# Kernel optimization log

Measured on AMD Instinct MI355X. Metric: run time of the kernel, lower is better.

The kernel has to match this reference:

```python
"""One inference step of a hybrid autoregressive decoder trunk (DEPTH layers) serving a prompt group and a sample group with the same weights.

Per layer:
  a = RMSNorm(x)*(1+scale1)+shift1                       (adaLN from per-sequence c)
  one combined input projection -> [HGRN2 q,f,i,g | GatedDeltaNet q,k,v,z,beta,a | branch gates a,b]
  HGRN2 branch: gated linear recurrence with state expansion, lower-bounded forget gate, output gate
  GatedDeltaNet branch: causal depthwise conv (width 4) + SiLU on q/k/v, L2-norm q/k, per-head decay, delta rule, gated RMSNorm
  merge = sigmoid(gate_a)*(o_hgrn W_a) + sigmoid(gate_b)*(o_gdn W_b); mix = merge W_o
  x = x + gate1 * RMSNorm(mix)                               (sandwich norm)
  a = RMSNorm(x)*(1+scale2)+shift2; x = x + gate2 * RMSNorm(relu(a W_up)^2 W_down)

Inputs:
  x_prompt (BATCH, SEQ, D_MODEL)            new sequences, positions 0..SEQ-1
  x_sample (DEC_BATCH, DEC_SEQ, D_MODEL)    new tokens at positions PAST_LEN..PAST_LEN+DEC_SEQ-1
  state_hgrn (DEPTH, DEC_BATCH, HG_HEADS, HG_DK, HG_DV)        HGRN2 recurrent state
  state_gdn  (DEPTH, DEC_BATCH, GDN_V_HEADS, GDN_DK, GDN_DV)   gated-delta recurrent state
  cache_conv (DEPTH, DEC_BATCH, CONV_W-1, CONV_CH)             last CONV_W-1 pre-conv q/k/v rows
  c_prompt (BATCH, D_MODEL), c_sample (DEC_BATCH, D_MODEL)     conditioning vectors
  weights with a leading DEPTH axis (lb_logits has DEPTH+1 rows)
Returns the tuple:
  y_prompt (BATCH, SEQ, D_MODEL), y_sample (DEC_BATCH, DEC_SEQ, D_MODEL),
  state_hgrn_prompt (DEPTH, BATCH, HG_HEADS, HG_DK, HG_DV),
  state_gdn_prompt (DEPTH, BATCH, GDN_V_HEADS, GDN_DK, GDN_DV),
  cache_conv_prompt (DEPTH, BATCH, CONV_W-1, CONV_CH),
  state_hgrn_sample (DEPTH, DEC_BATCH, HG_HEADS, HG_DK, HG_DV),
  state_gdn_sample (DEPTH, DEC_BATCH, GDN_V_HEADS, GDN_DK, GDN_DV),
  cache_conv_sample (DEPTH, DEC_BATCH, CONV_W-1, CONV_CH)
"""
import math
import jax
import jax.numpy as jnp
from jax import lax
import numpy as np

D_MODEL = 2048
BATCH = 4
SEQ = 2048
DEPTH = 1
DEC_BATCH = 128
DEC_SEQ = 4

HG_HEADS = 16
HG_DK = 128
HG_DV = 128
HG_CHUNK = 32
GDN_QK_HEADS = 16
GDN_V_HEADS = 32
GDN_DK = 128
GDN_DV = 128
GDN_CHUNK = 64
CONV_W = 4
D_FF = 4 * D_MODEL
NORM_EPS = 1e-6

HG_W = HG_HEADS * HG_DK
HG_VW = HG_HEADS * HG_DV
GDN_QK_W = GDN_QK_HEADS * GDN_DK
GDN_V_W = GDN_V_HEADS * GDN_DV
CONV_CH = 2 * GDN_QK_W + GDN_V_W
GDN_SCALE = GDN_DK ** -0.5
IN_SPLITS = (HG_W, HG_W, HG_VW, HG_VW, GDN_QK_W, GDN_QK_W, GDN_V_W, GDN_V_W, GDN_V_HEADS, GDN_V_HEADS, D_MODEL, D_MODEL)
N_IN = 4 * HG_W + 2 * GDN_QK_W + 2 * GDN_V_W + 2 * GDN_V_HEADS + 2 * D_MODEL


def rmsnorm(x, g):
    x32 = x.astype(jnp.float32)
    return x32 * lax.rsqrt(jnp.mean(x32 * x32, axis=-1, keepdims=True) + NORM_EPS) * g.astype(jnp.float32)


def l2norm(x):
    return x * lax.rsqrt(jnp.sum(x * x, axis=-1, keepdims=True) + NORM_EPS)


def to_chunks(x, C, n):
    B, T = x.shape[0], x.shape[1]
    x = jnp.pad(x, [(0, 0), (0, n * C - T)] + [(0, 0)] * (x.ndim - 2))
    x = x.reshape((B, n, C) + x.shape[2:])
    return jnp.moveaxis(x, (1, 3), (0, 2))


def from_chunks(x, T):
    n, B, H, C, D = x.shape
    x = jnp.moveaxis(x, (0, 2), (1, 3)).reshape(B, n * C, H, D)
    return x[:, :T]


def hgrn2_scan(q, f, inp, S0):
    """HGRN2: S_t = diag(f_t) S_{t-1} + (1-f_t) outer i_t ; o_t = S_t^T q_t (chunkwise, exact per token).
    q, f: (B,T,H,DK); inp: (B,T,H,DV); S0: (B,H,DK,DV)."""
    T = q.shape[1]
    C = min(HG_CHUNK, T)
    n = -(-T // C)
    log_f = jnp.log(f)
    k = 1.0 - f
    qc, gc, kc, ic = [to_chunks(a, C, n) for a in (q, log_f, k, inp)]
    causal = jnp.tril(jnp.ones((C, C), dtype=bool))
    ref = C // 2

    def step(S, xs):
        q_, g_, k_, i_ = xs
        G = jnp.cumsum(g_, axis=2)
        G_ref = G[:, :, ref:ref + 1]
        G_last = G[:, :, C - 1:C]
        A = jnp.einsum('bhtd,bhsd->bhts', q_ * jnp.exp(G - G_ref), k_ * jnp.exp(G_ref - G))
        A = jnp.where(causal, A, 0.0)
        o = (jnp.einsum('bhts,bhsv->bhtv', A, i_)
             + jnp.einsum('bhtd,bhdv->bhtv', q_ * jnp.exp(G), S))
        S = (jnp.exp(G_last[:, :, 0])[..., None] * S
             + jnp.einsum('bhsd,bhsv->bhdv', k_ * jnp.exp(G_last - G), i_))
        return S, o

    S, o = lax.scan(step, S0, (qc, gc, kc, ic))
    return from_chunks(o, T), S


def gdn_scan(q, k, v, log_a, beta, S0):
    """Gated delta rule: S_t = a_t (I - b_t k_t k_t^T) S_{t-1} + b_t k_t v_t^T ; o_t = S_t^T q_t
    (chunkwise WY form, exact per token). q,k: (B,T,H,DK); v: (B,T,H,DV); log_a, beta: (B,T,H)."""
    T = q.shape[1]
    C = min(GDN_CHUNK, T)
    n = -(-T // C)
    qc, kc, vc, gc, bc = [to_chunks(a, C, n) for a in (q, k, v, log_a, beta)]
    incl = jnp.tril(jnp.ones((C, C), dtype=bool))
    strict = jnp.tril(jnp.ones((C, C), dtype=bool), -1)
    eye = jnp.eye(C, dtype=jnp.float32)

    def step(S, xs):
        q_, k_, v_, g_, b_ = xs
        gam = jnp.cumsum(g_, axis=-1)
        L = jnp.exp(jnp.where(incl, gam[..., :, None] - gam[..., None, :], -jnp.inf))
        kb = k_ * b_[..., None]
        A = jnp.where(strict, jnp.einsum('bhtd,bhsd->bhts', kb, k_) * L, 0.0)
        rhs = jnp.concatenate([v_ * b_[..., None], kb * jnp.exp(gam)[..., None]], axis=-1)
        X = lax.linalg.triangular_solve(A + eye, rhs, left_side=True, lower=True, unit_diagonal=True)
        u, w = X[..., :GDN_DV], X[..., GDN_DV:]
        v_new = u - jnp.einsum('bhtd,bhdv->bhtv', w, S)
        attn = jnp.einsum('bhtd,bhsd->bhts', q_, k_) * L
        o = (jnp.einsum('bhtd,bhdv->bhtv', q_ * jnp.exp(gam)[..., None], S)
             + jnp.einsum('bhts,bhsv->bhtv', attn, v_new))
        g_last = gam[..., C - 1:C]
        S = (jnp.exp(g_last)[..., None] * S
             + jnp.einsum('bhsd,bhsv->bhdv', k_ * jnp.exp(g_last - gam)[..., None], v_new))
        return S, o

    S, o = lax.scan(step, S0, (qc, kc, vc, gc, bc))
    return from_chunks(o, T), S


def token_mixer(a, conv_buf, s_hg, s_gdn, lb, w_in, conv_w, A_log, dt_bias,
                hg_norm_g, gdn_norm_g, w_out_hg, w_out_gdn, w_o):
    B, T, _ = a.shape
    f32 = jnp.float32
    proj = jnp.matmul(a, w_in).astype(f32)
    offsets = [int(o) for o in np.cumsum(IN_SPLITS)[:-1]]
    hq, hf, hi, hg, gq, gk, gv, gz, gb, ga, gate_a, gate_b = jnp.split(proj, offsets, axis=-1)

    q_h = jax.nn.silu(hq).reshape(B, T, HG_HEADS, HG_DK)
    f_h = (lb + (1.0 - lb) * jax.nn.sigmoid(hf)).reshape(B, T, HG_HEADS, HG_DK)
    i_h = hi.reshape(B, T, HG_HEADS, HG_DV)
    o_hg, s_hg_new = hgrn2_scan(q_h, f_h, i_h, s_hg.astype(f32))
    o_hg = (rmsnorm(o_hg, hg_norm_g) * jax.nn.silu(hg.reshape(B, T, HG_HEADS, HG_DV))).reshape(B, T, HG_VW)

    u = jnp.concatenate([gq, gk, gv], axis=-1)
    ucat = jnp.concatenate([conv_buf.astype(f32), u], axis=1)
    cw = conv_w.astype(f32)
    conv = cw[0] * ucat[:, 0:T]
    for j in range(1, CONV_W):
        conv = conv + cw[j] * ucat[:, j:j + T]
    conv_buf_new = ucat[:, T:]
    conv = jax.nn.silu(conv)
    cq, ck, cv = jnp.split(conv, [GDN_QK_W, 2 * GDN_QK_W], axis=-1)
    rep = GDN_V_HEADS // GDN_QK_HEADS
    q_g = jnp.repeat(l2norm(cq.reshape(B, T, GDN_QK_HEADS, GDN_DK)), rep, axis=2) * GDN_SCALE
    k_g = jnp.repeat(l2norm(ck.reshape(B, T, GDN_QK_HEADS, GDN_DK)), rep, axis=2)
    v_g = cv.reshape(B, T, GDN_V_HEADS, GDN_DV)
    beta = jax.nn.sigmoid(gb)
    log_a = -jnp.exp(A_log.astype(f32)) * jax.nn.softplus(ga + dt_bias.astype(f32))
    o_gdn, s_gdn_new = gdn_scan(q_g, k_g, v_g, log_a, beta, s_gdn.astype(f32))
    o_gdn = (rmsnorm(o_gdn, gdn_norm_g) * jax.nn.silu(gz.reshape(B, T, GDN_V_HEADS, GDN_DV))).reshape(B, T, GDN_V_W)

    merged = (jax.nn.sigmoid(gate_a) * jnp.matmul(o_hg, w_out_hg)
              + jax.nn.sigmoid(gate_b) * jnp.matmul(o_gdn, w_out_gdn))
    return jnp.matmul(merged, w_o), conv_buf_new, s_hg_new, s_gdn_new


def run_trunk(x, c, conv_buf, st_hg, st_gdn, lb_logits, w_ada, b_ada, norm_g, w_in, conv_w,
              A_log, dt_bias, hg_norm_g, gdn_norm_g, w_out_hg, w_out_gdn, w_o, w_up, w_down):
    f32 = jnp.float32
    lbs = jnp.cumsum(jax.nn.softmax(lb_logits.astype(f32), axis=0), axis=0)
    h = x.astype(f32)
    cs = jax.nn.silu(c.astype(f32))
    new_conv, new_hg, new_gdn = [], [], []
    for l in range(DEPTH):
        mod = jnp.matmul(cs, w_ada[l]) + b_ada[l]
        sh1, sc1, g1, sh2, sc2, g2 = [m[:, None, :] for m in jnp.split(mod, 6, axis=-1)]
        a = rmsnorm(h, norm_g[l, 0]) * (1.0 + sc1) + sh1
        mix, cb, shg, sgd = token_mixer(a, conv_buf[l], st_hg[l], st_gdn[l], lbs[l], w_in[l], conv_w[l],
                                        A_log[l], dt_bias[l], hg_norm_g[l], gdn_norm_g[l],
                                        w_out_hg[l], w_out_gdn[l], w_o[l])
        h = h + g1 * rmsnorm(mix, norm_g[l, 1])
        a = rmsnorm(h, norm_g[l, 2]) * (1.0 + sc2) + sh2
        ff = jnp.matmul(jnp.square(jax.nn.relu(jnp.matmul(a, w_up[l]))), w_down[l])
        h = h + g2 * rmsnorm(ff, norm_g[l, 3])
        new_conv.append(cb)
        new_hg.append(shg)
        new_gdn.append(sgd)
    return h.astype(x.dtype), jnp.stack(new_conv), jnp.stack(new_hg), jnp.stack(new_gdn)


def setup_inputs(seed: int = 0) -> dict:
    key = jax.random.key(seed)
    ks = jax.random.split(key, 24)
    f32 = jnp.float32

    def nrm(k, shape, scale):
        return jax.random.normal(k, shape, f32) * scale

    dt = jnp.exp(jax.random.uniform(ks[14], (DEPTH, GDN_V_HEADS), f32, math.log(1e-3), math.log(1e-1)))
    return {
        "x_prompt": nrm(ks[0], (BATCH, SEQ, D_MODEL), 1.0),
        "x_sample": nrm(ks[1], (DEC_BATCH, DEC_SEQ, D_MODEL), 1.0),
        "state_hgrn": nrm(ks[2], (DEPTH, DEC_BATCH, HG_HEADS, HG_DK, HG_DV), 0.5),
        "state_gdn": nrm(ks[3], (DEPTH, DEC_BATCH, GDN_V_HEADS, GDN_DK, GDN_DV), 0.1),
        "cache_conv": nrm(ks[4], (DEPTH, DEC_BATCH, CONV_W - 1, CONV_CH), 1.0),
        "c_prompt": nrm(ks[5], (BATCH, D_MODEL), 1.0),
        "c_sample": nrm(ks[6], (DEC_BATCH, D_MODEL), 1.0),
        "lb_logits": nrm(ks[7], (DEPTH + 1, HG_W), 0.1),
        "w_ada": nrm(ks[8], (DEPTH, D_MODEL, 6 * D_MODEL), 0.5 * D_MODEL ** -0.5),
        "b_ada": nrm(ks[9], (DEPTH, 6 * D_MODEL), 0.02),
        "norm_g": 1.0 + nrm(ks[10], (DEPTH, 4, D_MODEL), 0.02),
        "w_in": nrm(ks[11], (DEPTH, D_MODEL, N_IN), D_MODEL ** -0.5),
        "conv_w": nrm(ks[12], (DEPTH, CONV_W, CONV_CH), CONV_W ** -0.5),
        "A_log": jnp.log(jax.random.uniform(ks[13], (DEPTH, GDN_V_HEADS), f32, 1.0, 16.0)),
        "dt_bias": dt + jnp.log(-jnp.expm1(-dt)),
        "hg_norm_g": 1.0 + nrm(ks[15], (DEPTH, HG_DV), 0.02),
        "gdn_norm_g": 1.0 + nrm(ks[16], (DEPTH, GDN_DV), 0.02),
        "w_out_hg": nrm(ks[17], (DEPTH, HG_VW, D_MODEL), HG_VW ** -0.5),
        "w_out_gdn": nrm(ks[18], (DEPTH, GDN_V_W, D_MODEL), GDN_V_W ** -0.5),
        "w_o": nrm(ks[19], (DEPTH, D_MODEL, D_MODEL), D_MODEL ** -0.5),
        "w_up": nrm(ks[20], (DEPTH, D_MODEL, D_FF), D_MODEL ** -0.5),
        "w_down": nrm(ks[21], (DEPTH, D_FF, D_MODEL), D_FF ** -0.5),
    }


def reference(x_prompt, x_sample, state_hgrn, state_gdn, cache_conv, c_prompt, c_sample,
              lb_logits, w_ada, b_ada, norm_g, w_in, conv_w, A_log, dt_bias, hg_norm_g, gdn_norm_g,
              w_out_hg, w_out_gdn, w_o, w_up, w_down):
    sdt = state_hgrn.dtype
    zero_conv = jnp.zeros((DEPTH, BATCH, CONV_W - 1, CONV_CH), cache_conv.dtype)
    zero_hg = jnp.zeros((DEPTH, BATCH, HG_HEADS, HG_DK, HG_DV), sdt)
    zero_gdn = jnp.zeros((DEPTH, BATCH, GDN_V_HEADS, GDN_DK, GDN_DV), state_gdn.dtype)
    y_prompt, conv_p, hg_p, gdn_p = run_trunk(
        x_prompt, c_prompt, zero_conv, zero_hg, zero_gdn, lb_logits, w_ada, b_ada, norm_g, w_in, conv_w,
        A_log, dt_bias, hg_norm_g, gdn_norm_g, w_out_hg, w_out_gdn, w_o, w_up, w_down)
    y_sample, conv_s, hg_s, gdn_s = run_trunk(
        x_sample, c_sample, cache_conv, state_hgrn, state_gdn, lb_logits, w_ada, b_ada, norm_g, w_in, conv_w,
        A_log, dt_bias, hg_norm_g, gdn_norm_g, w_out_hg, w_out_gdn, w_o, w_up, w_down)
    return (y_prompt, y_sample,
            hg_p.astype(sdt), gdn_p.astype(state_gdn.dtype), conv_p.astype(cache_conv.dtype),
            hg_s.astype(sdt), gdn_s.astype(state_gdn.dtype), conv_s.astype(cache_conv.dtype))
```

## Files before the change

kernel.hip:

```cpp
#include <hip/hip_runtime.h>
#include <hip/hip_cooperative_groups.h>
#include <cstdio>
#include <cstdint>
namespace cg = cooperative_groups;
__device__ __forceinline__ int lane_id_() { int l; asm volatile("v_mbcnt_lo_u32_b32 %0, -1, 0\n\tv_mbcnt_hi_u32_b32 %0, -1, %0" : "=v"(l)); return l; }
namespace pg8 {
#define PG8_LAS __attribute__((address_space(3)))
typedef unsigned short bf16_t;
typedef short bf16x8 __attribute__((ext_vector_type(8)));
typedef float f32x4 __attribute__((ext_vector_type(4)));
typedef unsigned u32x4 __attribute__((ext_vector_type(4)));
constexpr int BM = 256, BK = 64, HALF = 128, HTB = HALF * BK * 2  , STAGE_BYTES = 8 * HTB, NXCD = 8, WGM = 8;

__host__ __device__ __forceinline__ int lds_byte(int r, int c) { const int st = (r >> 4) * 2 + (c >> 5), rr = r & 15, cc = c & 31, ob = rr * 64 + cc * 2; return st * 1024 + (ob ^ (((ob >> 9) & 1) << 5)); }
__host__ __device__ __forceinline__ void stage_rc(int b, int& R, int& C) { const int st = b / 1024, sb = b % 1024, swz = sb ^ (((sb >> 9) & 1) << 5); R = (st >> 1) * 16 + swz / 64; C = (st & 1) * 32 + (swz % 64) / 2; }
__host__ __device__ __forceinline__ int perm32(int rho) { const int n = rho >> 4, i = rho & 15; return 8 * (i >> 2) + 4 * n + (i & 3); }

struct Unit { int pm, pn; };
struct Gemm { const bf16_t* A; const bf16_t* Bt; int lda, ldb, K; };

struct StaticOrder {
    int nM, nN, nwg, G, c;
    __host__ __device__ void init(int M, int N, int G_, int c_) { nM = M / BM; nN = N / BM; nwg = nM * nN; G = G_; c = c_; }
    __host__ __device__ bool next(int i, Unit& u) const {
        const long L = (long)i * G + c; if (L >= nwg) return false;
        int wgid = (int)L; { const int q = nwg / NXCD, r = nwg % NXCD, xcd = wgid % NXCD, off = wgid / NXCD; wgid = (xcd < r ? xcd * (q + 1) : r * (q + 1) + (xcd - r) * q) + off; }
        const int nig = WGM * nN, gid = wgid / nig, fm = gid * WGM, gsz = (nM - fm) < WGM ? (nM - fm) : WGM;
        u.pm = fm + ((wgid % nig) % gsz); u.pn = (wgid % nig) / gsz; return true;
    }
    __device__ __forceinline__ void a_ready(const Unit&) const {}
    __device__ __forceinline__ void done(const Unit&) const {}
};

__device__ __forceinline__ unsigned cvt_pk_bf16(float lo, float hi) { unsigned r; asm volatile("v_cvt_pk_bf16_f32 %0, %1, %2" : "=v"(r) : "v"(lo), "v"(hi)); return r; }

template <class Epi, class Sched, bool ALIGN_EPI = false, bool SP2 = false>
__device__ __forceinline__ void gemm_phase(PG8_LAS unsigned char* lds, const Gemm g, const Sched& S, const Epi& E, int wid_in) {
    const int wid = wid_in, lane = lane_id_(), tid = wid * 64 + lane, wr = wid >> 2, wc = wid & 3, fr = lane & 15, fq = lane >> 4;
    const int K = g.K, nt = K / BK;
    unsigned voffA[2], voffB[2];
#pragma unroll
    for (int i = 0; i < 2; ++i) { int R, C; stage_rc(tid * 16 + i * 8192, R, C); const int Rb = Epi::PERM ? ((R & ~31) + perm32(R & 31)) : R;
        voffA[i] = (unsigned)(R * g.lda + C) * 2u; voffB[i] = (unsigned)(Rb * g.ldb + C) * 2u; }
    const size_t kstep = (size_t)(BK * 2);
    const size_t hstepA = (size_t)HALF * g.lda * 2, hstepB = (size_t)HALF * g.ldb * 2;
    const size_t tstepA = 2 * hstepA, tstepB = 2 * hstepB;
    const unsigned ldsw = (unsigned)wid * 1024u;
    const int aoff = lds_byte(wr * 64 + fr, fq * 8), boff = lds_byte(wc * 32 + fr, fq * 8);
#define PG8_SA(b, h) (((b) * 2 + (h)) * HTB)
#define PG8_SB(b, h) ((4 + (b) * 2 + (h)) * HTB)
#define PG8_STAGE(bufoff, gbase, voff) do { _Pragma("unroll") for (int _i = 0; _i < 2; ++_i) \
        __builtin_amdgcn_global_load_lds((const unsigned*)((const char*)(gbase) + (voff)[_i]), (PG8_LAS unsigned*)(lds + (bufoff) + ldsw + _i * 8192), 16, 0, 0); } while (0)
#define PG8_LDA(dst, b, h) do { _Pragma("unroll") for (int m = 0; m < 4; ++m) _Pragma("unroll") for (int k = 0; k < 2; ++k) dst[m][k] = *(const PG8_LAS bf16x8*)(lds + PG8_SA(b, h) + aoff + m * 2048 + k * 1024); } while (0)
#define PG8_LDB(dst, b, h) do { _Pragma("unroll") for (int n = 0; n < 2; ++n) _Pragma("unroll") for (int k = 0; k < 2; ++k) dst[n][k] = *(const PG8_LAS bf16x8*)(lds + PG8_SB(b, h) + boff + n * 2048 + k * 1024); } while (0)
#define PG8_MMA(ai, bj, At, Bt) do { __builtin_amdgcn_s_setprio(1); _Pragma("unroll") for (int m = 0; m < 4; ++m) _Pragma("unroll") for (int n = 0; n < 2; ++n) _Pragma("unroll") for (int k = 0; k < 2; ++k) \
        acc[ai][bj][m][n] = __builtin_amdgcn_mfma_f32_16x16x32_bf16(Bt[n][k], At[m][k], acc[ai][bj][m][n], 0, 0, 0); __builtin_amdgcn_s_setprio(0); } while (0)
#define PG8_WAIT_V(n) asm volatile("s_waitcnt vmcnt(" #n ")" ::: "memory")
#define PG8_WAIT_L(n) asm volatile("s_waitcnt lgkmcnt(" #n ")" ::: "memory")
#define PG8_BAR __builtin_amdgcn_s_barrier()
#define PG8_SCHED __builtin_amdgcn_sched_barrier(0)
    Unit cur, nxt; int ui = 0;
    if (!S.next(0, cur)) return;
    f32x4 acc[2][2][4][2];
#pragma unroll
    for (int a = 0; a < 2; ++a)
#pragma unroll
        for (int b = 0; b < 2; ++b)
#pragma unroll
            for (int m = 0; m < 4; ++m)
#pragma unroll
                for (int n = 0; n < 2; ++n) acc[a][b][m][n] = (f32x4){0.f, 0.f, 0.f, 0.f};
    bf16x8 At[4][2], B0[2][2], B1[2][2];
    const char* cA = (const char*)g.A + (size_t)cur.pm * tstepA; const char* cB = (const char*)g.Bt + (size_t)cur.pn * tstepB;
    S.a_ready(cur);
    if constexpr (SP2) {
        PG8_STAGE(PG8_SB(0, 0), cB, voffB); PG8_STAGE(PG8_SB(0, 1), cB + hstepB, voffB); PG8_STAGE(PG8_SA(0, 0), cA, voffA); PG8_STAGE(PG8_SA(0, 1), cA + hstepA, voffA);
        if (wr == 1) PG8_BAR;
        PG8_WAIT_V(2); PG8_BAR;
        PG8_STAGE(PG8_SB(1, 0), cB + kstep, voffB); PG8_STAGE(PG8_SA(1, 0), cA + kstep, voffA); PG8_STAGE(PG8_SB(1, 1), cB + hstepB + kstep, voffB);
        PG8_WAIT_V(6); PG8_BAR;
    } else {
        PG8_STAGE(PG8_SB(0, 0), cB, voffB); PG8_STAGE(PG8_SA(0, 0), cA, voffA); PG8_STAGE(PG8_SB(0, 1), cB + hstepB, voffB); PG8_STAGE(PG8_SA(0, 1), cA + hstepA, voffA);
        if (wr == 1) PG8_BAR;
        PG8_WAIT_V(4); PG8_BAR;
        PG8_STAGE(PG8_SB(1, 0), cB + kstep, voffB); PG8_STAGE(PG8_SA(1, 0), cA + kstep, voffA); PG8_STAGE(PG8_SB(1, 1), cB + hstepB + kstep, voffB);
        PG8_WAIT_V(6); PG8_BAR;
    }
    for (;;) {
        const bool has_next = S.next(ui + 1, nxt);
        const char* nA = has_next ? (const char*)g.A + (size_t)nxt.pm * tstepA : cA; const char* nB = has_next ? (const char*)g.Bt + (size_t)nxt.pn * tstepB : cB;
        for (int t = 0; t < nt; t += 2) {
            const bool last = (t == nt - 2);
            const char* a1 = cA + (size_t)(t + 1) * kstep;
            const char* a2 = last ? nA : cA + (size_t)(t + 2) * kstep; const char* b2 = last ? nB : cB + (size_t)(t + 2) * kstep;
            const char* a3 = a2 + kstep; const char* b3 = b2 + kstep;
            if (last && has_next) S.a_ready(nxt);
            if constexpr (SP2) {
            PG8_LDB(B0, 0, 0); PG8_LDB(B1, 0, 1); PG8_SCHED; PG8_LDA(At, 0, 0); PG8_STAGE(PG8_SA(1, 1), a1 + hstepA, voffA);
            PG8_WAIT_V(8); PG8_WAIT_L(0); PG8_BAR; PG8_MMA(0, 0, At, B0); PG8_MMA(0, 1, At, B1); PG8_BAR; PG8_SCHED;
            PG8_LDA(At, 0, 1); PG8_STAGE(PG8_SB(0, 0), b2, voffB); PG8_STAGE(PG8_SB(0, 1), b2 + hstepB, voffB); PG8_STAGE(PG8_SA(0, 0), a2, voffA);
            PG8_WAIT_V(8); PG8_WAIT_L(0); PG8_BAR; PG8_MMA(1, 0, At, B0); PG8_MMA(1, 1, At, B1); PG8_BAR; PG8_SCHED;
            PG8_LDB(B0, 1, 0); PG8_LDB(B1, 1, 1); PG8_SCHED; PG8_LDA(At, 1, 0); PG8_STAGE(PG8_SA(0, 1), a2 + hstepA, voffA);
            PG8_WAIT_V(8); PG8_WAIT_L(0); PG8_BAR; PG8_MMA(0, 0, At, B0); PG8_MMA(0, 1, At, B1); PG8_BAR; PG8_SCHED;
            PG8_LDA(At, 1, 1); PG8_STAGE(PG8_SB(1, 0), b3, voffB); PG8_STAGE(PG8_SB(1, 1), b3 + hstepB, voffB); PG8_STAGE(PG8_SA(1, 0), a3, voffA);
            PG8_WAIT_V(8); PG8_WAIT_L(0); PG8_BAR; PG8_MMA(1, 0, At, B0); PG8_MMA(1, 1, At, B1); PG8_BAR; PG8_SCHED;
            } else {
            PG8_LDB(B0, 0, 0); PG8_SCHED; PG8_LDA(At, 0, 0); PG8_STAGE(PG8_SA(1, 1), a1 + hstepA, voffA);
            PG8_WAIT_L(8); PG8_BAR; PG8_WAIT_L(0); PG8_MMA(0, 0, At, B0); PG8_BAR; PG8_SCHED;
            PG8_LDB(B1, 0, 1); PG8_STAGE(PG8_SB(0, 0), b2, voffB);
            PG8_BAR; PG8_WAIT_L(0); PG8_MMA(0, 1, At, B1); PG8_BAR;
            PG8_LDA(At, 0, 1); PG8_STAGE(PG8_SA(0, 0), a2, voffA);
            PG8_BAR; PG8_WAIT_L(0); PG8_MMA(1, 0, At, B0); PG8_BAR; PG8_SCHED;
            PG8_STAGE(PG8_SB(0, 1), b2 + hstepB, voffB);
            PG8_WAIT_V(6); PG8_BAR; PG8_MMA(1, 1, At, B1); PG8_BAR;
            PG8_LDB(B0, 1, 0); PG8_SCHED; PG8_LDA(At, 1, 0); PG8_STAGE(PG8_SA(0, 1), a2 + hstepA, voffA);
            PG8_WAIT_L(8); PG8_BAR; PG8_WAIT_L(0); PG8_MMA(0, 0, At, B0); PG8_BAR; PG8_SCHED;
            PG8_LDB(B1, 1, 1); PG8_STAGE(PG8_SB(1, 0), b3, voffB);
            PG8_BAR; PG8_WAIT_L(0); PG8_MMA(0, 1, At, B1); PG8_BAR;
            PG8_LDA(At, 1, 1); PG8_STAGE(PG8_SA(1, 0), a3, voffA);
            PG8_BAR; PG8_WAIT_L(0); PG8_MMA(1, 0, At, B0); PG8_BAR; PG8_SCHED;
            PG8_STAGE(PG8_SB(1, 1), b3 + hstepB, voffB);
            PG8_WAIT_V(6); PG8_BAR; PG8_MMA(1, 1, At, B1); PG8_BAR;
            }
        }
        if constexpr (ALIGN_EPI) { if (wr == 0) PG8_BAR; }
        if constexpr (!Epi::AFTER_DRAIN) { E(acc, cur, wr, wc, fr, fq); S.done(cur); }
        if (!has_next) break;
#pragma unroll
        for (int a = 0; a < 2; ++a)
#pragma unroll
            for (int b = 0; b < 2; ++b)
#pragma unroll
                for (int m = 0; m < 4; ++m)
#pragma unroll
                    for (int n = 0; n < 2; ++n) acc[a][b][m][n] = (f32x4){0.f, 0.f, 0.f, 0.f};
        cur = nxt; cA = nA; cB = nB; ++ui;
        if constexpr (ALIGN_EPI) { if (wr == 1) PG8_BAR; }
    }
    PG8_WAIT_V(0);
    if constexpr (!ALIGN_EPI) { if (wr == 0) PG8_BAR; }
    PG8_BAR;
    if constexpr (Epi::AFTER_DRAIN) { E.fused(acc, cur, wr, wc, fr, fq, lds, wid, lane); S.done(cur); }
#undef PG8_SA
#undef PG8_SB
#undef PG8_STAGE
#undef PG8_LDA
#undef PG8_LDB
#undef PG8_MMA
#undef PG8_WAIT_V
#undef PG8_WAIT_L
#undef PG8_BAR
#undef PG8_SCHED
}
}


#define LAS __attribute__((address_space(3)))
typedef unsigned short bf16;
typedef float f32x4 __attribute__((ext_vector_type(4)));
typedef float f32x2 __attribute__((ext_vector_type(2)));
typedef short bf16x8 __attribute__((ext_vector_type(8)));
typedef unsigned u32x4 __attribute__((ext_vector_type(4)));
typedef unsigned u32x2 __attribute__((ext_vector_type(2)));

constexpr int NWAVES = 8, NTHREADS = 512;
constexpr int DM = 2048, MROWS = 8704, NPROMPT = 8192, NSEQ = 132, SEQ = 2048, DSEQ = 4;
constexpr int N_IN = 24640, N_INP = 24832, CONVCH = 8192, DFF = 8192, NADA = 12288;
constexpr float EPS = 1e-6f;
constexpr int LDS_BYTES = 147456;

enum { I_XP = 0, I_XS, I_SHG, I_SGD, I_CC, I_CP, I_CS, I_LB, I_WADA, I_BADA, I_NG, I_WIN, I_CW, I_ALOG, I_DTB, I_HGN, I_GDN, I_WOHG, I_WOGD, I_WO, I_WUP, I_WDN };
constexpr size_t O_Y = 0, O_HGP = 17825792, O_GDP = 18874368, O_CCP = 20971520, O_HGS = 21069824, O_GDS = 54624256, O_CCS = 121733120, O_END = 124878848;
constexpr size_t MiB = 1u << 20;
constexpr size_t WS_MOD = 1 * MiB, WS_BTOUT = 8 * MiB, WS_BTO = 32 * MiB, WS_BTUP = 40 * MiB, WS_BTDN = 72 * MiB, WS_BTIN = 104 * MiB, WS_A1 = 201 * MiB;
constexpr size_t WS_QHP = 235 * MiB, WS_FP = 267 * MiB, WS_IP = 331 * MiB, WS_UP = 363 * MiB, WS_GH = 491 * MiB, WS_GZ = 525 * MiB, WS_SA = 593 * MiB, WS_SB = 627 * MiB, WS_BL = 661 * MiB;
constexpr size_t WS_QHS = 664 * MiB, WS_FS = 666 * MiB, WS_IS = 670 * MiB, WS_US = 672 * MiB;
constexpr size_t WS_GREC = 680 * MiB, WS_HREC = 104 * MiB, WS_UCS = 218 * MiB, WS_O16 = 235 * MiB;
constexpr size_t WS_OA = 363 * MiB, WS_T1 = 680 * MiB, WS_MG = 748 * MiB, WS_MIX = 782 * MiB, WS_H = 850 * MiB, WS_U2 = 235 * MiB, WS_FF = 782 * MiB;
constexpr size_t WS_END = 970 * MiB;

__device__ __forceinline__ unsigned f2bf(float f) { unsigned u = __float_as_uint(f); return (u + 0x7fffu + ((u >> 16) & 1u)) >> 16; }
typedef float f32x2c_t __attribute__((ext_vector_type(2))); typedef __bf16 bf16x2c_t __attribute__((ext_vector_type(2)));
__device__ __forceinline__ unsigned pk2(float lo, float hi) { f32x2c_t v = {lo, hi}; bf16x2c_t b = __builtin_convertvector(v, bf16x2c_t); return __builtin_bit_cast(unsigned, b); }
__device__ __forceinline__ float bf2f(unsigned h) { return __uint_as_float(h << 16); }
__device__ __forceinline__ float bflo(unsigned w) { return __uint_as_float(w << 16); }
__device__ __forceinline__ float bfhi(unsigned w) { return __uint_as_float(w & 0xffff0000u); }
__device__ __forceinline__ float sigmoidf_(float x) { return __builtin_amdgcn_rcpf(1.0f + __expf(-x)); }
__device__ __forceinline__ float siluf_(float x) { return x * sigmoidf_(x); }
__device__ __forceinline__ float wave_sum(float v) {
#pragma unroll
    for (int o = 1; o < 64; o <<= 1) v += __shfl_xor(v, o);
    return v;
}
__device__ __forceinline__ float wave_sum_sw(float v) {
    v += __builtin_bit_cast(float, __builtin_amdgcn_ds_swizzle(__builtin_bit_cast(int, v), (1 << 10) | 0x1f));
    v += __builtin_bit_cast(float, __builtin_amdgcn_ds_swizzle(__builtin_bit_cast(int, v), (2 << 10) | 0x1f));
    v += __builtin_bit_cast(float, __builtin_amdgcn_ds_swizzle(__builtin_bit_cast(int, v), (4 << 10) | 0x1f));
    v += __builtin_bit_cast(float, __builtin_amdgcn_ds_swizzle(__builtin_bit_cast(int, v), (8 << 10) | 0x1f));
    v += __builtin_bit_cast(float, __builtin_amdgcn_ds_swizzle(__builtin_bit_cast(int, v), (16 << 10) | 0x1f));
    return __builtin_bit_cast(float, __builtin_amdgcn_readlane(__builtin_bit_cast(int, v), 0)) + __builtin_bit_cast(float, __builtin_amdgcn_readlane(__builtin_bit_cast(int, v), 32));
}
#define LDS_WAIT() asm volatile("s_waitcnt lgkmcnt(0)" ::: "memory")

struct Args { const float* in[22]; float* out; unsigned char* ws; int ph_lo, ph_hi; };
typedef __attribute__((address_space(4))) const unsigned char* kargp_t;
struct PA {
    kargp_t kp;
    static __device__ __forceinline__ PA get() { PA p; p.kp = (kargp_t)__builtin_amdgcn_kernarg_segment_ptr(); asm volatile("" : "+s"(p.kp)); return p; }
    __device__ __forceinline__ const float* in(int i) const { typedef const float* cfp; return ((__attribute__((address_space(4))) const cfp*)kp)[i]; }
    __device__ __forceinline__ float* out() const { typedef float* fp; return *((__attribute__((address_space(4))) const fp*)(kp + 176)); }
    __device__ __forceinline__ unsigned char* ws() const { typedef unsigned char* up; return *((__attribute__((address_space(4))) const up*)(kp + 184)); }
    __device__ __forceinline__ int ph_lo() const { return *((__attribute__((address_space(4))) const int*)(kp + 192)); }
    __device__ __forceinline__ int ph_hi() const { return *((__attribute__((address_space(4))) const int*)(kp + 196)); }
};
static_assert(sizeof(Args) == 200, "Args layout");
__device__ __forceinline__ bool ph_in(int k) { const PA p = PA::get(); return p.ph_lo() <= k && k < p.ph_hi(); }

template <int MODE> __device__ __forceinline__ float actf(float v) {
    if (MODE == 1) return siluf_(v);
    if (MODE == 2) return sigmoidf_(v);
    if (MODE == 3) { const float r = fmaxf(v, 0.f); return r * r; }
    return v;
}
template <int MODE> __device__ __forceinline__ void tile_store_bf16(const f32x4 (&acc)[2][2][4][2], bf16* base, int ld, int row0, int col0) {
#pragma unroll
    for (int ai = 0; ai < 2; ++ai)
#pragma unroll
        for (int m = 0; m < 4; ++m) {
            bf16* rowp = base + (size_t)(row0 + ai * 128 + m * 16) * ld + col0;
#pragma unroll
            for (int bj = 0; bj < 2; ++bj) {
                const f32x4 v0 = acc[ai][bj][m][0], v1 = acc[ai][bj][m][1];
                u32x4 w;
                w.x = pk2(actf<MODE>(v0[0]), actf<MODE>(v0[1])); w.y = pk2(actf<MODE>(v0[2]), actf<MODE>(v0[3]));
                w.z = pk2(actf<MODE>(v1[0]), actf<MODE>(v1[1])); w.w = pk2(actf<MODE>(v1[2]), actf<MODE>(v1[3]));
                *(u32x4*)(rowp + bj * 128) = w;
            }
        }
}
__device__ __forceinline__ void tile_store_f32(const f32x4 (&acc)[2][2][4][2], float* base, int ld, int row0, int col0) {
#pragma unroll
    for (int ai = 0; ai < 2; ++ai)
#pragma unroll
        for (int m = 0; m < 4; ++m) {
            float* rowp = base + (size_t)(row0 + ai * 128 + m * 16) * ld + col0;
#pragma unroll
            for (int bj = 0; bj < 2; ++bj) { *(f32x4*)(rowp + bj * 128) = acc[ai][bj][m][0]; *(f32x4*)(rowp + bj * 128 + 4) = acc[ai][bj][m][1]; }
        }
}

struct EpiIn {
    static constexpr bool PERM = true, AFTER_DRAIN = false;
    unsigned char* ws; const float *lbl, *alog, *dtb;
    __device__ __forceinline__ void operator()(const f32x4 (&acc)[2][2][4][2], const pg8::Unit& u, int wr, int wc, int fr, int fq) const {
        const int pn = u.pn, row0 = u.pm * 256 + wr * 64 + fr, cl = wc * 32 + 8 * fq;
        const bool smp = u.pm >= 32; const int rowq = smp ? row0 - NPROMPT : row0;
        if (pn >= 8 && pn < 16) {
            const int c0 = (pn - 8) * 256 + cl;
            float lb[2][8];
#pragma unroll
            for (int bj = 0; bj < 2; ++bj)
#pragma unroll
                for (int j = 0; j < 8; ++j) { const int c = c0 + bj * 128 + j; lb[bj][j] = sigmoidf_(lbl[c] - lbl[2048 + c]); }
#pragma unroll
            for (int ai = 0; ai < 2; ++ai)
#pragma unroll
                for (int m = 0; m < 4; ++m) {
                    float* rowp = (float*)(ws + (smp ? WS_FS : WS_FP)) + (size_t)(rowq + ai * 128 + m * 16) * 2048 + c0;
#pragma unroll
                    for (int bj = 0; bj < 2; ++bj) {
                        const f32x4 v0 = acc[ai][bj][m][0], v1 = acc[ai][bj][m][1]; f32x4 o0, o1;
#pragma unroll
                        for (int j = 0; j < 4; ++j) { o0[j] = lb[bj][j] + (1.f - lb[bj][j]) * sigmoidf_(v0[j]); o1[j] = lb[bj][4 + j] + (1.f - lb[bj][4 + j]) * sigmoidf_(v1[j]); }
                        *(f32x4*)(rowp + bj * 128) = o0; *(f32x4*)(rowp + bj * 128 + 4) = o1;
                    }
                }
            return;
        }
        if (pn == 96) {
            if (wc < 2) {
#pragma unroll
                for (int ai = 0; ai < 2; ++ai)
#pragma unroll
                    for (int m = 0; m < 4; ++m) {
                        float* rowp = (float*)(ws + WS_BL) + (size_t)(row0 + ai * 128 + m * 16) * 64 + cl;
                        const f32x4 v0 = acc[ai][0][m][0], v1 = acc[ai][0][m][1]; f32x4 o0, o1;
#pragma unroll
                        for (int j = 0; j < 4; ++j) {
                            if (wc == 0) { o0[j] = sigmoidf_(v0[j]); o1[j] = sigmoidf_(v1[j]); }
                            else { const int h0 = 8 * fq + j, h1 = 8 * fq + 4 + j; const float x0 = v0[j] + dtb[h0], x1 = v1[j] + dtb[h1];
                                   o0[j] = -expf(alog[h0]) * (fmaxf(x0, 0.f) + log1pf(expf(-fabsf(x0)))); o1[j] = -expf(alog[h1]) * (fmaxf(x1, 0.f) + log1pf(expf(-fabsf(x1)))); }
                        }
                        *(f32x4*)(rowp) = o0; *(f32x4*)(rowp + 4) = o1;
                    }
            }
            return;
        }
        size_t boff; int ld, c0, mode, rowb = row0;
        if (pn < 8)       { boff = smp ? WS_QHS : WS_QHP; ld = 2048; c0 = pn * 256; mode = 1; rowb = rowq; }
        else if (pn < 24) { boff = smp ? WS_IS : WS_IP;   ld = 2048; c0 = (pn - 16) * 256; mode = 0; rowb = rowq; }
        else if (pn < 32) { boff = WS_GH; ld = 2048; c0 = (pn - 24) * 256; mode = 1; }
        else if (pn < 64) { boff = smp ? WS_US : WS_UP;   ld = 8192; c0 = (pn - 32) * 256; mode = 0; rowb = rowq; }
        else if (pn < 80) { boff = WS_GZ; ld = 4096; c0 = (pn - 64) * 256; mode = 1; }
        else if (pn < 88) { boff = WS_SA; ld = 2048; c0 = (pn - 80) * 256; mode = 2; }
        else              { boff = WS_SB; ld = 2048; c0 = (pn - 88) * 256; mode = 2; }
        bf16* base = (bf16*)(ws + boff);
        if (mode == 0) tile_store_bf16<0>(acc, base, ld, rowb, c0 + cl);
        else if (mode == 1) tile_store_bf16<1>(acc, base, ld, rowb, c0 + cl);
        else tile_store_bf16<2>(acc, base, ld, rowb, c0 + cl);
    }
};
struct EpiOut1 {
    static constexpr bool PERM = true, AFTER_DRAIN = false;
    float* T1; const bf16* SA;
    __device__ __forceinline__ void operator()(const f32x4 (&acc)[2][2][4][2], const pg8::Unit& u, int wr, int wc, int fr, int fq) const {
        const int row0 = u.pm * 256 + wr * 64 + fr, c0 = u.pn * 256 + wc * 32 + 8 * fq;
#pragma unroll
        for (int ai = 0; ai < 2; ++ai)
#pragma unroll
            for (int m = 0; m < 4; ++m) {
                const size_t ro = (size_t)(row0 + ai * 128 + m * 16) * 2048 + c0;
#pragma unroll
                for (int bj = 0; bj < 2; ++bj) {
                    const u32x4 s = *(const u32x4*)(SA + ro + bj * 128);
                    const f32x4 v0 = acc[ai][bj][m][0], v1 = acc[ai][bj][m][1];
                    f32x4 o0 = {v0[0] * bflo(s.x), v0[1] * bfhi(s.x), v0[2] * bflo(s.y), v0[3] * bfhi(s.y)};
                    f32x4 o1 = {v1[0] * bflo(s.z), v1[1] * bfhi(s.z), v1[2] * bflo(s.w), v1[3] * bfhi(s.w)};
                    *(f32x4*)(T1 + ro + bj * 128) = o0; *(f32x4*)(T1 + ro + bj * 128 + 4) = o1;
                }
            }
    }
};
struct EpiOut2 {
    static constexpr bool PERM = true, AFTER_DRAIN = false;
    const float* T1; const bf16* SB; bf16* MG;
    __device__ __forceinline__ void operator()(const f32x4 (&acc)[2][2][4][2], const pg8::Unit& u, int wr, int wc, int fr, int fq) const {
        const int row0 = u.pm * 256 + wr * 64 + fr, c0 = u.pn * 256 + wc * 32 + 8 * fq;
#pragma unroll
        for (int ai = 0; ai < 2; ++ai)
#pragma unroll
            for (int m = 0; m < 4; ++m) {
                const size_t ro = (size_t)(row0 + ai * 128 + m * 16) * 2048 + c0;
#pragma unroll
                for (int bj = 0; bj < 2; ++bj) {
                    const u32x4 s = *(const u32x4*)(SB + ro + bj * 128);
                    const f32x4 t0 = *(const f32x4*)(T1 + ro + bj * 128), t1 = *(const f32x4*)(T1 + ro + bj * 128 + 4);
                    const f32x4 v0 = acc[ai][bj][m][0], v1 = acc[ai][bj][m][1];
                    u32x4 w;
                    w.x = pk2(t0[0] + v0[0] * bflo(s.x), t0[1] + v0[1] * bfhi(s.x)); w.y = pk2(t0[2] + v0[2] * bflo(s.y), t0[3] + v0[3] * bfhi(s.y));
                    w.z = pk2(t1[0] + v1[0] * bflo(s.z), t1[1] + v1[1] * bfhi(s.z)); w.w = pk2(t1[2] + v1[2] * bflo(s.w), t1[3] + v1[3] * bfhi(s.w));
                    *(u32x4*)(MG + ro + bj * 128) = w;
                }
            }
    }
};
struct EpiF32 {
    static constexpr bool PERM = true, AFTER_DRAIN = false;
    float* O; int ld;
    __device__ __forceinline__ void operator()(const f32x4 (&acc)[2][2][4][2], const pg8::Unit& u, int wr, int wc, int fr, int fq) const {
        tile_store_f32(acc, O, ld, u.pm * 256 + wr * 64 + fr, u.pn * 256 + wc * 32 + 8 * fq);
    }
};
struct EpiRelu2 {
    static constexpr bool PERM = true, AFTER_DRAIN = false;
    bf16* O; int ld;
    __device__ __forceinline__ void operator()(const f32x4 (&acc)[2][2][4][2], const pg8::Unit& u, int wr, int wc, int fr, int fq) const {
        tile_store_bf16<3>(acc, O, ld, u.pm * 256 + wr * 64 + fr, u.pn * 256 + wc * 32 + 8 * fq);
    }
};

__device__ __forceinline__ void transpose_item(const float* W, int N, bf16* WT, int ldk, int k0, int n0, int nrow0, LAS float* scr, int lane) {
#pragma unroll 8
    for (int i = 0; i < 32; ++i) { const int kk = 2 * i + (lane >> 5); scr[kk * 33 + (lane & 31)] = W[(size_t)(k0 + kk) * N + n0 + (lane & 31)]; }
    LDS_WAIT(); asm volatile("" ::: "memory");
    const int c = lane & 7;
#pragma unroll
    for (int j = 0; j < 4; ++j) { const int n = (lane >> 3) + 8 * j; const LAS float* s = scr + (8 * c) * 33 + n;
        u32x4 o; o.x = pk2(s[0 * 33], s[1 * 33]); o.y = pk2(s[2 * 33], s[3 * 33]); o.z = pk2(s[4 * 33], s[5 * 33]); o.w = pk2(s[6 * 33], s[7 * 33]);
        *(u32x4*)(WT + (size_t)(nrow0 + n) * ldk + k0 + 8 * c) = o; }
    LDS_WAIT(); asm volatile("" ::: "memory");
}
__device__ __forceinline__ void mod_item(const PA& a, LAS unsigned char* lds, int cb, int tid, int wid, int lane) {
    constexpr int AST = 264;
    LAS bf16* As = (LAS bf16*)lds;
    const float* cp = a.in(I_CP); const float* cs = a.in(I_CS); const float* W = a.in(I_WADA); const float* bada = a.in(I_BADA);
    float* mod = (float*)(a.ws() + WS_MOD);
    const int nt = wid & 3, mh = wid >> 2, fr = lane & 15, fq = lane >> 4, n = cb * 64 + nt * 16 + fr;
    f32x4 acc[5];
#pragma unroll
    for (int i = 0; i < 5; ++i) acc[i] = (f32x4){0.f, 0.f, 0.f, 0.f};
    for (int kc = 0; kc < 8; ++kc) {
        __syncthreads();
        for (int e = tid; e < 144 * 64; e += NTHREADS) {
            const int s = e >> 6, q = e & 63; u32x2 w = {0u, 0u};
            if (s < NSEQ) { const float* src = (s < 4 ? cp + (size_t)s * 2048 : cs + (size_t)(s - 4) * 2048) + kc * 256 + q * 4; const f32x4 x = *(const f32x4*)src;
                w.x = pk2(siluf_(x[0]), siluf_(x[1])); w.y = pk2(siluf_(x[2]), siluf_(x[3])); }
            *(LAS u32x2*)(As + s * AST + q * 4) = w;
        }
        __syncthreads();
#pragma unroll 2
        for (int ks = 0; ks < 8; ++ks) {
            const int k0 = kc * 256 + ks * 32 + 8 * fq;
            bf16x8 b;
#pragma unroll
            for (int j = 0; j < 8; ++j) b[j] = (short)f2bf(W[(size_t)(k0 + j) * NADA + n]);
#pragma unroll
            for (int i = 0; i < 5; ++i) {
                const int mt = mh * 5 + i;
                if (mt < 9) { const bf16x8 av = *(const LAS bf16x8*)(As + (mt * 16 + fr) * AST + ks * 32 + 8 * fq);
                    acc[i] = __builtin_amdgcn_mfma_f32_16x16x32_bf16(av, b, acc[i], 0, 0, 0); }
            }
        }
    }
    const float bb = bada[n];
#pragma unroll
    for (int i = 0; i < 5; ++i)
#pragma unroll
        for (int r = 0; r < 4; ++r) { const int s = (mh * 5 + i) * 16 + 4 * fq + r; if (s < NSEQ) mod[(size_t)s * NADA + n] = acc[i][r] + bb; }
}

__device__ __forceinline__ const float* xrow_ptr(const PA& a, int row) { return row < NPROMPT ? a.in(I_XP) + (size_t)row * DM : a.in(I_XS) + (size_t)(row - NPROMPT) * DM; }
__device__ __forceinline__ int seq_of_row(int row) { return row < NPROMPT ? (row >> 11) : 4 + ((row - NPROMPT) >> 2); }

__device__ __forceinline__ float ldg_agent(const float* p) { return __hip_atomic_load(p, __ATOMIC_RELAXED, __HIP_MEMORY_SCOPE_AGENT); }
__device__ __forceinline__ float xhalf_sum(float v) { return v + __shfl_xor(v, 32); }
__device__ __forceinline__ void hgrn_item(const PA& a, LAS float* wl, int b, int h, int quarter, int lane) {
    const bf16* Qh = (const bf16*)(a.ws() + WS_QHS); const float* F = (const float*)(a.ws() + WS_FS); const bf16* Ih = (const bf16*)(a.ws() + WS_IS);
    bf16* O16 = (bf16*)(a.ws() + WS_O16);
    const int c = lane & 31, hh = lane >> 5, dv = quarter * 32 + c;
    const unsigned sidx = (unsigned)((b * 16 + h) * 128 + 64 * hh) * 128u + dv;
    float S[64];
    { const float* s0 = a.in(I_SHG) + sidx;
#pragma unroll
        for (int j = 0; j < 64; ++j) S[j] = s0[j * 128]; }
    LAS float* qs = wl; LAS float* fs = wl + 128;
#pragma unroll 1
    for (int t = 0; t < DSEQ; ++t) {
        const unsigned ro = (unsigned)(b * DSEQ + t) * 2048u + h * 128;
        const float q0 = bf2f(Qh[ro + lane]), q1 = bf2f(Qh[ro + 64 + lane]), f0 = F[ro + lane], f1 = F[ro + 64 + lane], iv = bf2f(Ih[ro + dv]);
        qs[lane] = q0; qs[64 + lane] = q1; fs[lane] = f0; fs[64 + lane] = f1;
        float o0 = 0.f, o1 = 0.f, o2 = 0.f, o3 = 0.f;
#pragma unroll
        for (int j4 = 0; j4 < 16; ++j4) {
            const f32x4 q4 = *(const LAS f32x4*)(qs + 64 * hh + 4 * j4), f4 = *(const LAS f32x4*)(fs + 64 * hh + 4 * j4);
            S[4 * j4 + 0] = fmaf(f4[0], S[4 * j4 + 0] - iv, iv); o0 = fmaf(q4[0], S[4 * j4 + 0], o0);
            S[4 * j4 + 1] = fmaf(f4[1], S[4 * j4 + 1] - iv, iv); o1 = fmaf(q4[1], S[4 * j4 + 1], o1);
            S[4 * j4 + 2] = fmaf(f4[2], S[4 * j4 + 2] - iv, iv); o2 = fmaf(q4[2], S[4 * j4 + 2], o2);
            S[4 * j4 + 3] = fmaf(f4[3], S[4 * j4 + 3] - iv, iv); o3 = fmaf(q4[3], S[4 * j4 + 3], o3);
        }
        const float o = xhalf_sum((o0 + o1) + (o2 + o3));
        if (hh == 0) O16[(unsigned)(NPROMPT + b * DSEQ + t) * 6144u + h * 128 + dv] = (bf16)(pk2(o, 0.f) & 0xffffu);
    }
    float* so = a.out() + O_HGS + sidx;
#pragma unroll
    for (int j = 0; j < 64; ++j) so[j * 128] = S[j];
}
__device__ __forceinline__ void gdn_item(const PA& a, LAS float* wl, int b, int vh, int quarter, int lane) {
    const bf16* UC = (const bf16*)(a.ws() + WS_UCS); const float* BL = (const float*)(a.ws() + WS_BL);
    bf16* O16 = (bf16*)(a.ws() + WS_O16);
    const int c = lane & 31, hh = lane >> 5, dv = quarter * 32 + c, qh = vh >> 1;
    const unsigned sidx = (unsigned)((b * 32 + vh) * 128 + 64 * hh) * 128u + dv;
    float S[64];
    { const float* s0 = a.in(I_SGD) + sidx;
#pragma unroll
        for (int j = 0; j < 64; ++j) S[j] = s0[j * 128]; }
    LAS float* qs = wl; LAS float* ks = wl + 128;
#pragma unroll 1
    for (int t = 0; t < DSEQ; ++t) {
        const unsigned ro = (unsigned)(b * DSEQ + t) * 8192u + qh * 128, rv = (unsigned)(b * DSEQ + t) * 8192u + 4096 + vh * 128, rb = (unsigned)(NPROMPT + b * DSEQ + t) * 64u + vh;
        const float q0 = bf2f(UC[ro + lane]), q1 = bf2f(UC[ro + 64 + lane]), k0 = bf2f(UC[ro + 2048 + lane]), k1 = bf2f(UC[ro + 2048 + 64 + lane]), vv = bf2f(UC[rv + dv]);
        const float beta = ldg_agent(BL + rb), al = __expf(ldg_agent(BL + rb + 32));
        qs[lane] = q0; qs[64 + lane] = q1; ks[lane] = k0; ks[64 + lane] = k1;
        const float qk = wave_sum_sw(q0 * k0 + q1 * k1);
        float c0 = 0.f, c1 = 0.f, c2 = 0.f, c3 = 0.f, o0 = 0.f, o1 = 0.f, o2 = 0.f, o3 = 0.f;
#pragma unroll
        for (int j4 = 0; j4 < 16; ++j4) {
            const f32x4 k4 = *(const LAS f32x4*)(ks + 64 * hh + 4 * j4), q4 = *(const LAS f32x4*)(qs + 64 * hh + 4 * j4);
            c0 = fmaf(k4[0], S[4 * j4 + 0], c0); c1 = fmaf(k4[1], S[4 * j4 + 1], c1); c2 = fmaf(k4[2], S[4 * j4 + 2], c2); c3 = fmaf(k4[3], S[4 * j4 + 3], c3);
            o0 = fmaf(q4[0], S[4 * j4 + 0], o0); o1 = fmaf(q4[1], S[4 * j4 + 1], o1); o2 = fmaf(q4[2], S[4 * j4 + 2], o2); o3 = fmaf(q4[3], S[4 * j4 + 3], o3);
        }
        const float kS = xhalf_sum((c0 + c1) + (c2 + c3)), qS = xhalf_sum((o0 + o1) + (o2 + o3));
        const float dlt = beta * (vv - al * kS);
#pragma unroll
        for (int j4 = 0; j4 < 16; ++j4) {
            const f32x4 k4 = *(const LAS f32x4*)(ks + 64 * hh + 4 * j4);
            S[4 * j4 + 0] = fmaf(k4[0], dlt, al * S[4 * j4 + 0]); S[4 * j4 + 1] = fmaf(k4[1], dlt, al * S[4 * j4 + 1]);
            S[4 * j4 + 2] = fmaf(k4[2], dlt, al * S[4 * j4 + 2]); S[4 * j4 + 3] = fmaf(k4[3], dlt, al * S[4 * j4 + 3]);
        }
        if (hh == 0) O16[(unsigned)(NPROMPT + b * DSEQ + t) * 6144u + 2048 + vh * 128 + dv] = (bf16)(pk2(fmaf(al, qS, qk * dlt), 0.f) & 0xffffu);
    }
    float* so = a.out() + O_GDS + sidx;
#pragma unroll
    for (int j = 0; j < 64; ++j) so[j * 128] = S[j];
}

typedef float f32x16 __attribute__((ext_vector_type(16)));
typedef float f32x2_t __attribute__((ext_vector_type(2))); typedef __bf16 bf16x2_t __attribute__((ext_vector_type(2)));
#define MFMA32(a, b, c) __builtin_amdgcn_mfma_f32_32x32x16_bf16((a), (b), (c), 0, 0, 0)
__device__ __forceinline__ unsigned cvtpk(float lo, float hi) { f32x2_t v = {lo, hi}; bf16x2_t b = __builtin_convertvector(v, bf16x2_t); return __builtin_bit_cast(unsigned, b); }
__device__ __forceinline__ int crow_(int i, int h) { return (i & 3) + 8 * (i >> 2) + 4 * h; }
template <int S> __device__ __forceinline__ bf16x8 pack_acc(const f32x16& x) {
    u32x4 p; p.x = cvtpk(x[8 * S + 0], x[8 * S + 1]); p.y = cvtpk(x[8 * S + 2], x[8 * S + 3]); p.z = cvtpk(x[8 * S + 4], x[8 * S + 5]); p.w = cvtpk(x[8 * S + 6], x[8 * S + 7]);
    return __builtin_bit_cast(bf16x8, p);
}
__device__ __forceinline__ u32x4 afrag_rows(const LAS bf16* img, int stride, int row, int kt, int h) {
    const LAS u32x2* p = (const LAS u32x2*)(img + row * stride + 16 * kt + 4 * h);
    const u32x2 lo = p[0], hi = p[2];
    return (u32x4){lo.x, lo.y, hi.x, hi.y};
}
__device__ __forceinline__ u32x4 afrag_rows_scaled(const LAS bf16* img, int stride, int row, int kt, int h, float sc) {
    const u32x4 w = afrag_rows(img, stride, row, kt, h);
    return (u32x4){cvtpk(bflo(w.x) * sc, bfhi(w.x) * sc), cvtpk(bflo(w.y) * sc, bfhi(w.y) * sc), cvtpk(bflo(w.z) * sc, bfhi(w.z) * sc), cvtpk(bflo(w.w) * sc, bfhi(w.w) * sc)};
}
__device__ __forceinline__ int kidx_(int kt, int h, int j) { return 16 * kt + 8 * (j >> 2) + 4 * h + (j & 3); }

constexpr int GREC_BYTES = 73984;
constexpr int GR_W = 0, GR_Q = 16384, GR_K = 32768, GR_A = 49152, GR_U = 57344, GR_DEC = 73728, GR_IMG = 57344;
constexpr int HREC_BYTES = 57856;
constexpr int HR_Q = 0, HR_K = 16384, HR_A = 32768, HR_I = 40960, HR_DEC = 57344, HR_IMG = 57856;

constexpr int GP_QS = 0, GP_KS = 17408, GP_VS = 34816, GP_BG = 69632, GP_KK = 73728, GP_QK = 90368, GP_AS = 107008, GP_XL = 0, GP_ATT = 73728;
constexpr int GP_ST = 136, GP_XST = 264, GP_AST = 68, GP_KST = 65, GP_TST = 72;
__device__ __forceinline__ void gdn_prep_unit(const PA& a, LAS unsigned char* lds, int u, int tid, int wid, int lane) {
    asm volatile("" : "+v"(tid), "+v"(lane));
    unsigned char* ws = a.ws();
    const int b = u >> 9, qh = (u >> 5) & 15, c = u & 31;
    const bf16* UP = (const bf16*)(ws + WS_UP); const float* BL = (const float*)(ws + WS_BL); const float* cw = a.in(I_CW);
    LAS bf16* QS = (LAS bf16*)(lds + GP_QS); LAS bf16* KS = (LAS bf16*)(lds + GP_KS); LAS bf16* VS = (LAS bf16*)(lds + GP_VS);
    LAS float* BG = (LAS float*)(lds + GP_BG);
    LAS float* KKs = (LAS float*)(lds + GP_KK); LAS float* QKs = (LAS float*)(lds + GP_QK); LAS float* AS = (LAS float*)(lds + GP_AS);
    LAS bf16* XL = (LAS bf16*)(lds + GP_XL); LAS bf16* ATT = (LAS bf16*)(lds + GP_ATT);
    const int row0 = b * SEQ + c * 64;
    unsigned char* rec0 = ws + WS_GREC + (size_t)((b * 32 + 2 * qh) * 32 + c) * GREC_BYTES;
    {
        const int t = tid >> 3, cg = tid & 7;
#pragma unroll
        for (int m = 0; m < 2; ++m) {
            const int ch0 = m * 2048 + qh * 128 + cg * 16;
            float x[16];
#pragma unroll
            for (int e = 0; e < 16; ++e) x[e] = 0.f;
#pragma unroll
            for (int j = 0; j < 4; ++j) {
                const int tt = c * 64 + t - 3 + j;
                if (tt >= 0) {
                    const u32x4* src = (const u32x4*)(UP + (size_t)(row0 + t - 3 + j) * CONVCH + ch0);
                    const u32x4 w0 = src[0], w1 = src[1];
                    const f32x4* wp = (const f32x4*)(cw + (size_t)j * CONVCH + ch0);
                    const f32x4 c0 = wp[0], c1 = wp[1], c2 = wp[2], c3 = wp[3];
                    x[0] = fmaf(c0[0], bflo(w0.x), x[0]); x[1] = fmaf(c0[1], bfhi(w0.x), x[1]); x[2] = fmaf(c0[2], bflo(w0.y), x[2]); x[3] = fmaf(c0[3], bfhi(w0.y), x[3]);
                    x[4] = fmaf(c1[0], bflo(w0.z), x[4]); x[5] = fmaf(c1[1], bfhi(w0.z), x[5]); x[6] = fmaf(c1[2], bflo(w0.w), x[6]); x[7] = fmaf(c1[3], bfhi(w0.w), x[7]);
                    x[8] = fmaf(c2[0], bflo(w1.x), x[8]); x[9] = fmaf(c2[1], bfhi(w1.x), x[9]); x[10] = fmaf(c2[2], bflo(w1.y), x[10]); x[11] = fmaf(c2[3], bfhi(w1.y), x[11]);
                    x[12] = fmaf(c3[0], bflo(w1.z), x[12]); x[13] = fmaf(c3[1], bfhi(w1.z), x[13]); x[14] = fmaf(c3[2], bflo(w1.w), x[14]); x[15] = fmaf(c3[3], bfhi(w1.w), x[15]);
                }
            }
            float ss = 0.f;
#pragma unroll
            for (int e = 0; e < 16; ++e) { x[e] = siluf_(x[e]); ss = fmaf(x[e], x[e], ss); }
            ss += __shfl_xor(ss, 1); ss += __shfl_xor(ss, 2); ss += __shfl_xor(ss, 4);
            float r = rsqrtf(ss + EPS); if (m == 0) r *= 0.08838834764831845f;
            u32x4 o0, o1;
            o0.x = cvtpk(x[0] * r, x[1] * r); o0.y = cvtpk(x[2] * r, x[3] * r); o0.z = cvtpk(x[4] * r, x[5] * r); o0.w = cvtpk(x[6] * r, x[7] * r);
            o1.x = cvtpk(x[8] * r, x[9] * r); o1.y = cvtpk(x[10] * r, x[11] * r); o1.z = cvtpk(x[12] * r, x[13] * r); o1.w = cvtpk(x[14] * r, x[15] * r);
            LAS u32x4* dst = (LAS u32x4*)((m ? KS : QS) + t * GP_ST + cg * 16);
            dst[0] = o0; dst[1] = o1;
            asm volatile("" ::: "memory");
        }
#pragma unroll
        for (int m = 0; m < 2; ++m) {
            const int cl = cg * 32 + m * 16;
            const int ch0 = 4096 + (2 * qh) * 128 + cl;
            float x[16];
#pragma unroll
            for (int e = 0; e < 16; ++e) x[e] = 0.f;
#pragma unroll
            for (int j = 0; j < 4; ++j) {
                const int tt = c * 64 + t - 3 + j;
                if (tt >= 0) {
                    const u32x4* src = (const u32x4*)(UP + (size_t)(row0 + t - 3 + j) * CONVCH + ch0);
                    const u32x4 w0 = src[0], w1 = src[1];
                    const f32x4* wp = (const f32x4*)(cw + (size_t)j * CONVCH + ch0);
                    const f32x4 c0 = wp[0], c1 = wp[1], c2 = wp[2], c3 = wp[3];
                    x[0] = fmaf(c0[0], bflo(w0.x), x[0]); x[1] = fmaf(c0[1], bfhi(w0.x), x[1]); x[2] = fmaf(c0[2], bflo(w0.y), x[2]); x[3] = fmaf(c0[3], bfhi(w0.y), x[3]);
                    x[4] = fmaf(c1[0], bflo(w0.z), x[4]); x[5] = fmaf(c1[1], bfhi(w0.z), x[5]); x[6] = fmaf(c1[2], bflo(w0.w), x[6]); x[7] = fmaf(c1[3], bfhi(w0.w), x[7]);
                    x[8] = fmaf(c2[0], bflo(w1.x), x[8]); x[9] = fmaf(c2[1], bfhi(w1.x), x[9]); x[10] = fmaf(c2[2], bflo(w1.y), x[10]); x[11] = fmaf(c2[3], bfhi(w1.y), x[11]);
                    x[12] = fmaf(c3[0], bflo(w1.z), x[12]); x[13] = fmaf(c3[1], bfhi(w1.z), x[13]); x[14] = fmaf(c3[2], bflo(w1.w), x[14]); x[15] = fmaf(c3[3], bfhi(w1.w), x[15]);
                }
            }
#pragma unroll
            for (int e = 0; e < 16; ++e) x[e] = siluf_(x[e]);
            u32x4 o0, o1;
            o0.x = cvtpk(x[0], x[1]); o0.y = cvtpk(x[2], x[3]); o0.z = cvtpk(x[4], x[5]); o0.w = cvtpk(x[6], x[7]);
            o1.x = cvtpk(x[8], x[9]); o1.y = cvtpk(x[10], x[11]); o1.z = cvtpk(x[12], x[13]); o1.w = cvtpk(x[14], x[15]);
            LAS u32x4* dst = (LAS u32x4*)(VS + (cl >> 7) * (64 * GP_ST) + t * GP_ST + (cl & 127));
            dst[0] = o0; dst[1] = o1;
            asm volatile("" ::: "memory");
        }
        if (tid < 256) { const int vhh = tid >> 7, k = (tid >> 6) & 1, tt = tid & 63;
            BG[k * 128 + vhh * 64 + tt] = BL[(size_t)(row0 + tt) * 64 + k * 32 + 2 * qh + vhh]; }
    }
    __syncthreads(); asm volatile("" : "+v"(tid), "+v"(lane));
    if (wid < 2) {
        float g = BG[128 + wid * 64 + lane];
#pragma unroll
        for (int o = 1; o < 64; o <<= 1) { const float v = __shfl_up(g, o); if (lane >= o) g += v; }
        const float g63 = __shfl(g, 63);
        BG[256 + wid * 64 + lane] = g; BG[384 + wid * 64 + lane] = __expf(g); BG[512 + wid * 64 + lane] = __expf(g63 - g);
        if (lane == 63) *(float*)(rec0 + (size_t)wid * 32 * GREC_BYTES + GR_DEC) = __expf(g63);
    }
    {
        const int m = wid >> 2, rt = (wid >> 1) & 1, ct = wid & 1, r = lane & 31, h = lane >> 5;
        const LAS bf16* Am = (m ? QS : KS) + (32 * rt + r) * GP_ST + 8 * h; const LAS bf16* Bm = KS + (32 * ct + r) * GP_ST + 8 * h;
        f32x16 acc;
#pragma unroll
        for (int i = 0; i < 16; ++i) acc[i] = 0.f;
#pragma unroll
        for (int kt = 0; kt < 8; ++kt) acc = MFMA32(*(const LAS bf16x8*)(Am + 16 * kt), *(const LAS bf16x8*)(Bm + 16 * kt), acc);
        LAS float* dst = (m ? QKs : KKs) + 32 * ct + r;
#pragma unroll
        for (int i = 0; i < 16; ++i) dst[(32 * rt + crow_(i, h)) * GP_KST] = acc[i];
    }
    __syncthreads(); asm volatile("" : "+v"(tid), "+v"(lane));
    float att[16];
    {
        const int vhh = tid >> 8, e = tid & 255;
        const LAS float* bet = BG + vhh * 64; const LAS float* gam = BG + 256 + vhh * 64;
#pragma unroll
        for (int n = 0; n < 16; ++n) {
            const int idx = e + 256 * n, t = idx >> 6, s = idx & 63;
            const float L = (t >= s) ? __expf(gam[t] - gam[s]) : 0.f;
            AS[(vhh * 64 + t) * GP_AST + s] = (t > s) ? bet[t] * KKs[t * GP_KST + s] * L : 0.f;
            att[n] = -QKs[t * GP_KST + s] * L;
        }
#pragma unroll
        for (int n = 0; n < 4; ++n) {
            const int task = tid + 512 * n, vh2 = task >> 10, f = (task >> 6) & 15, l = task & 63, rt = f >> 3, kt = f & 7, r = l & 31, h = l >> 5;
            const u32x4 w = afrag_rows_scaled(QS, GP_ST, 32 * rt + r, kt, h, BG[384 + vh2 * 64 + 32 * rt + r]);
            *(u32x4*)(rec0 + (size_t)vh2 * 32 * GREC_BYTES + GR_Q + (f * 64 + l) * 16) = w;
        }
#pragma unroll
        for (int n = 0; n < 4; ++n) {
            const int task = tid + 512 * n, vh2 = task >> 10, f = (task >> 6) & 15, l = task & 63, dt = f >> 2, ts = f & 3, r = l & 31, h = l >> 5;
            float v[8];
#pragma unroll
            for (int j = 0; j < 8; ++j) { const int tok = kidx_(ts, h, j); v[j] = -bf2f(KS[tok * GP_ST + 32 * dt + r]) * BG[512 + vh2 * 64 + tok]; }
            *(u32x4*)(rec0 + (size_t)vh2 * 32 * GREC_BYTES + GR_K + (f * 64 + l) * 16) = (u32x4){cvtpk(v[0], v[1]), cvtpk(v[2], v[3]), cvtpk(v[4], v[5]), cvtpk(v[6], v[7])};
        }
    }
    __syncthreads(); asm volatile("" : "+v"(tid), "+v"(lane));
    {
        const int vhh = tid >> 8, e = tid & 255;
#pragma unroll
        for (int n = 0; n < 16; ++n) { const int idx = e + 256 * n, t = idx >> 6, s = idx & 63; ATT[(vhh * 64 + t) * GP_TST + s] = (bf16)(cvtpk(att[n], 0.f) & 0xffffu); }
    }
    float X[64];
#pragma unroll
    for (int i = 0; i < 64; ++i) X[i] = 0.f;
    {
        const int vhh = tid >> 8, cc = tid & 255;
        const LAS float* bet = BG + vhh * 64; const LAS float* eg = BG + 384 + vhh * 64;
        const LAS bf16* src = (cc < 128) ? (VS + vhh * (64 * GP_ST) + cc) : (KS + (cc - 128));
        const bool isw = cc >= 128;
#define GDN_SOLVE_QUARTER(QQ) \
        _Pragma("unroll 1") for (int tb = 4 * (QQ); tb < 4 * (QQ) + 4; ++tb) { \
            float rr[4]; \
            _Pragma("unroll") for (int i = 0; i < 4; ++i) { const int t = 4 * tb + i; const float bt = bet[t] * (isw ? eg[t] : 1.f); rr[i] = bf2f(src[t * GP_ST]) * bt; } \
            const LAS float* ar = AS + (vhh * 64 + 4 * tb) * GP_AST; \
            _Pragma("unroll") for (int s4 = 0; s4 < 4 * (QQ) + 4; ++s4) { \
                const f32x4 a0 = *(const LAS f32x4*)(ar + 4 * s4), a1 = *(const LAS f32x4*)(ar + GP_AST + 4 * s4), a2 = *(const LAS f32x4*)(ar + 2 * GP_AST + 4 * s4), a3 = *(const LAS f32x4*)(ar + 3 * GP_AST + 4 * s4); \
                _Pragma("unroll") for (int e = 0; e < 4; ++e) { const float x = X[4 * s4 + e]; rr[0] = fmaf(-a0[e], x, rr[0]); rr[1] = fmaf(-a1[e], x, rr[1]); rr[2] = fmaf(-a2[e], x, rr[2]); rr[3] = fmaf(-a3[e], x, rr[3]); } \
                if ((s4 & 1) == 1) asm volatile("" : "+v"(ar) : "v"(rr[0])); \
            } \
            const f32x4 d1 = *(const LAS f32x4*)(ar + GP_AST + 4 * tb), d2 = *(const LAS f32x4*)(ar + 2 * GP_AST + 4 * tb), d3 = *(const LAS f32x4*)(ar + 3 * GP_AST + 4 * tb); \
            rr[1] = fmaf(-d1[0], rr[0], rr[1]); \
            rr[2] = fmaf(-d2[0], rr[0], rr[2]); rr[2] = fmaf(-d2[1], rr[1], rr[2]); \
            rr[3] = fmaf(-d3[0], rr[0], rr[3]); rr[3] = fmaf(-d3[1], rr[1], rr[3]); rr[3] = fmaf(-d3[2], rr[2], rr[3]); \
            _Pragma("unroll") for (int j = 4 * (QQ); j < 4 * (QQ) + 4; ++j) if (j == tb) { X[4 * j] = rr[0]; X[4 * j + 1] = rr[1]; X[4 * j + 2] = rr[2]; X[4 * j + 3] = rr[3]; } \
        }
        GDN_SOLVE_QUARTER(0) GDN_SOLVE_QUARTER(1) GDN_SOLVE_QUARTER(2) GDN_SOLVE_QUARTER(3)
#undef GDN_SOLVE_QUARTER
    }
    __syncthreads(); asm volatile("" : "+v"(tid), "+v"(lane));
    {
        const int vhh = tid >> 8, cc = tid & 255; const float sg = (cc < 128) ? -1.f : 1.f;
#pragma unroll
        for (int t = 0; t < 64; ++t) XL[(vhh * 64 + t) * GP_XST + cc] = (bf16)(cvtpk(X[t] * sg, 0.f) & 0xffffu);
    }
    __syncthreads(); asm volatile("" : "+v"(tid), "+v"(lane));
    {
#pragma unroll
        for (int n = 0; n < 4; ++n) {
            const int task = tid + 512 * n, vh2 = task >> 10, f = (task >> 6) & 15, l = task & 63, rt = f >> 3, kt = f & 7, r = l & 31, h = l >> 5;
            const u32x4 w = afrag_rows(XL + vh2 * (64 * GP_XST) + 128, GP_XST, 32 * rt + r, kt, h);
            *(u32x4*)(rec0 + (size_t)vh2 * 32 * GREC_BYTES + GR_W + (f * 64 + l) * 16) = w;
        }
#pragma unroll
        for (int n = 0; n < 2; ++n) {
            const int task = tid + 512 * n, vh2 = task >> 9, f = (task >> 6) & 7, l = task & 63, slab = f >> 1, rt = f & 1, r = l & 31, h = l >> 5;
            const LAS bf16* src = XL + (vh2 * 64 + 32 * rt) * GP_XST + 32 * slab + r;
            unsigned w[8];
#pragma unroll
            for (int i2 = 0; i2 < 8; ++i2) w[i2] = (unsigned)src[crow_(2 * i2, h) * GP_XST] | ((unsigned)src[crow_(2 * i2 + 1, h) * GP_XST] << 16);
            u32x4* dst = (u32x4*)(rec0 + (size_t)vh2 * 32 * GREC_BYTES + GR_U + (f * 64 + l) * 32);
            dst[0] = (u32x4){w[0], w[1], w[2], w[3]}; dst[1] = (u32x4){w[4], w[5], w[6], w[7]};
        }
#pragma unroll
        for (int n = 0; n < 2; ++n) {
            const int task = tid + 512 * n, vh2 = task >> 9, f = (task >> 6) & 7, l = task & 63, rt = f >> 2, ts = f & 3, r = l & 31, h = l >> 5;
            const u32x4 w = afrag_rows(ATT + vh2 * (64 * GP_TST), GP_TST, 32 * rt + r, ts, h);
            *(u32x4*)(rec0 + (size_t)vh2 * 32 * GREC_BYTES + GR_A + (f * 64 + l) * 16) = w;
        }
    }
    __syncthreads(); asm volatile("" : "+v"(tid), "+v"(lane));
}

constexpr int HP_QT = 0, HP_KT = 17408, HP_QH = 34816, HP_KH = 52224, HP_IS = 69632, HP_GS = 87040, HP_AT = 90112;
__device__ __forceinline__ void hgrn_prep_unit(const PA& a, LAS unsigned char* lds, int u, int tid, int wid, int lane) {
    asm volatile("" : "+v"(tid), "+v"(lane));
    unsigned char* ws = a.ws();
    const int b = u >> 9, hd = (u >> 5) & 15, c = u & 31;
    const bf16* QhP = (const bf16*)(ws + WS_QHP); const float* FP = (const float*)(ws + WS_FP); const bf16* IP = (const bf16*)(ws + WS_IP);
    LAS bf16* QT = (LAS bf16*)(lds + HP_QT); LAS bf16* KT = (LAS bf16*)(lds + HP_KT); LAS bf16* QH = (LAS bf16*)(lds + HP_QH); LAS bf16* KH = (LAS bf16*)(lds + HP_KH);
    LAS bf16* IS = (LAS bf16*)(lds + HP_IS); LAS float* GS = (LAS float*)(lds + HP_GS); LAS bf16* AT = (LAS bf16*)(lds + HP_AT);
    const int row0 = b * SEQ + c * 64;
    unsigned char* rec = ws + WS_HREC + (size_t)((b * 16 + hd) * 32 + c) * HREC_BYTES;
    {
        const int d = tid & 127, tq = tid >> 7;
        float G[16], qv[16], kv[16];
        const size_t base = (size_t)(row0 + 16 * tq) * 2048 + hd * 128 + d;
        float run = 0.f;
#pragma unroll
        for (int j = 0; j < 16; ++j) { const float f = FP[base + (size_t)j * 2048]; run += __logf(f); G[j] = run; kv[j] = 1.f - f; qv[j] = bf2f(QhP[base + (size_t)j * 2048]);
            IS[(16 * tq + j) * GP_ST + d] = IP[base + (size_t)j * 2048]; }
        GS[256 + tq * 128 + d] = run;
        __syncthreads(); asm volatile("" : "+v"(tid), "+v"(lane));
        float off = 0.f;
#pragma unroll
        for (int q = 0; q < 3; ++q) if (q < tq) off += GS[256 + q * 128 + d];
        if (tq == 2) GS[128 + d] = off + G[0];
        if (tq == 3) { const float g63 = off + G[15]; GS[d] = g63; *(float*)(rec + HR_DEC + d * 4) = __expf(g63); }
        __syncthreads(); asm volatile("" : "+v"(tid), "+v"(lane));
        const float gref = GS[128 + d], g63 = GS[d];
#pragma unroll
        for (int j = 0; j < 16; ++j) {
            const float g = off + G[j]; const int t = 16 * tq + j;
            QT[t * GP_ST + d] = (bf16)(cvtpk(qv[j] * __expf(g - gref), 0.f) & 0xffffu);
            KT[t * GP_ST + d] = (bf16)(cvtpk(kv[j] * __expf(gref - g), 0.f) & 0xffffu);
            QH[t * GP_ST + d] = (bf16)(cvtpk(qv[j] * __expf(g), 0.f) & 0xffffu);
            KH[t * GP_ST + d] = (bf16)(cvtpk(kv[j] * __expf(g63 - g), 0.f) & 0xffffu);
        }
    }
    __syncthreads(); asm volatile("" : "+v"(tid), "+v"(lane));
    if (wid < 4) {
        const int rt = wid >> 1, ct = wid & 1, r = lane & 31, h = lane >> 5;
        const LAS bf16* Am = QT + (32 * rt + r) * GP_ST + 8 * h; const LAS bf16* Bm = KT + (32 * ct + r) * GP_ST + 8 * h;
        f32x16 acc;
#pragma unroll
        for (int i = 0; i < 16; ++i) acc[i] = 0.f;
#pragma unroll
        for (int kt = 0; kt < 8; ++kt) acc = MFMA32(*(const LAS bf16x8*)(Am + 16 * kt), *(const LAS bf16x8*)(Bm + 16 * kt), acc);
#pragma unroll
        for (int i = 0; i < 16; ++i) { const int t = 32 * rt + crow_(i, h), s = 32 * ct + r; AT[t * GP_TST + s] = (bf16)(cvtpk(t >= s ? acc[i] : 0.f, 0.f) & 0xffffu); }
    } else {
        const int t2 = tid - 256;
#pragma unroll
        for (int n = 0; n < 4; ++n) { const int task = t2 + 256 * n, f = task >> 6, l = task & 63, rt = f >> 3, kt = f & 7, r = l & 31, h = l >> 5;
            *(u32x4*)(rec + HR_Q + (f * 64 + l) * 16) = afrag_rows(QH, GP_ST, 32 * rt + r, kt, h); }
    }
    __syncthreads(); asm volatile("" : "+v"(tid), "+v"(lane));
    {
#pragma unroll
        for (int n = 0; n < 2; ++n) {
            const int task = tid + 512 * n, f = task >> 6, l = task & 63, dt = f >> 2, ts = f & 3, r = l & 31, h = l >> 5;
            unsigned short v[8];
#pragma unroll
            for (int j = 0; j < 8; ++j) v[j] = KH[kidx_(ts, h, j) * GP_ST + 32 * dt + r];
            *(u32x4*)(rec + HR_K + (f * 64 + l) * 16) = (u32x4){(unsigned)v[0] | ((unsigned)v[1] << 16), (unsigned)v[2] | ((unsigned)v[3] << 16), (unsigned)v[4] | ((unsigned)v[5] << 16), (unsigned)v[6] | ((unsigned)v[7] << 16)};
        }
#pragma unroll
        for (int n = 0; n < 2; ++n) {
            const int task = tid + 512 * n, f = task >> 6, l = task & 63, slab = f >> 2, ts = f & 3, r = l & 31, h = l >> 5;
            unsigned short v[8];
#pragma unroll
            for (int j = 0; j < 8; ++j) v[j] = IS[kidx_(ts, h, j) * GP_ST + 32 * slab + r];
            *(u32x4*)(rec + HR_I + (f * 64 + l) * 16) = (u32x4){(unsigned)v[0] | ((unsigned)v[1] << 16), (unsigned)v[2] | ((unsigned)v[3] << 16), (unsigned)v[4] | ((unsigned)v[5] << 16), (unsigned)v[6] | ((unsigned)v[7] << 16)};
        }
        {
            const int f = tid >> 6, l = tid & 63, rt = f >> 2, ts = f & 3, r = l & 31, h = l >> 5;
            *(u32x4*)(rec + HR_A + (f * 64 + l) * 16) = afrag_rows(AT, GP_TST, 32 * rt + r, ts, h);
        }
    }
    __syncthreads(); asm volatile("" : "+v"(tid), "+v"(lane));
}

template <int NP> __device__ __forceinline__ void stage_image(LAS unsigned char* lds, const unsigned char* rec, unsigned nbytes, int tid) {
    unsigned off0 = (unsigned)tid * 16u; asm volatile("" : "+v"(off0));
    u32x4 v[NP];
#pragma unroll
    for (int i = 0; i < NP; ++i) { if (i * (NTHREADS * 16) + (NTHREADS * 16) <= (int)nbytes || off0 + i * (NTHREADS * 16) < nbytes) v[i] = *(const u32x4*)(rec + i * (NTHREADS * 16) + off0); }
    __syncthreads();
#pragma unroll
    for (int i = 0; i < NP; ++i) { if (i * (NTHREADS * 16) + (NTHREADS * 16) <= (int)nbytes || off0 + i * (NTHREADS * 16) < nbytes) *(LAS u32x4*)(lds + i * (NTHREADS * 16) + off0) = v[i]; }
    __syncthreads();
}
#define LFRAG(off) (*(const LAS bf16x8*)(lds + (off)))
__device__ __forceinline__ void gdn_seq_block(const PA& a, LAS unsigned char* lds, int u, int tid, int wid, int lane) {
    unsigned char* ws = a.ws();
    const int b = u >> 5, vh = u & 31, slab = wid;
    bf16* O16 = (bf16*)(ws + WS_O16);
    f32x16 S[4];
#pragma unroll
    for (int d = 0; d < 4; ++d)
#pragma unroll
        for (int i = 0; i < 16; ++i) S[d][i] = 0.f;
    for (int c = 0; c < 32; ++c) {
        const unsigned char* rec = ws + WS_GREC + (size_t)((b * 32 + vh) * 32 + c) * GREC_BYTES;
        stage_image<7>(lds, rec, GR_IMG, tid);
        asm volatile("" : "+v"(lane));
        const int r = lane & 31, h = lane >> 5;
        if (wid < 4) {
            const float dec = ldg_agent((const float*)(rec + GR_DEC));
            f32x16 P1[2], P2[2];
#pragma unroll
            for (int rt = 0; rt < 2; ++rt) {
                const u32x4* up = (const u32x4*)(rec + GR_U + ((slab * 2 + rt) * 64 + lane) * 32);
                const u32x4 u0 = up[0], u1 = up[1];
                P1[rt][0] = bflo(u0.x); P1[rt][1] = bfhi(u0.x); P1[rt][2] = bflo(u0.y); P1[rt][3] = bfhi(u0.y); P1[rt][4] = bflo(u0.z); P1[rt][5] = bfhi(u0.z); P1[rt][6] = bflo(u0.w); P1[rt][7] = bfhi(u0.w);
                P1[rt][8] = bflo(u1.x); P1[rt][9] = bfhi(u1.x); P1[rt][10] = bflo(u1.y); P1[rt][11] = bfhi(u1.y); P1[rt][12] = bflo(u1.z); P1[rt][13] = bfhi(u1.z); P1[rt][14] = bflo(u1.w); P1[rt][15] = bfhi(u1.w);
#pragma unroll
                for (int i = 0; i < 16; ++i) P2[rt][i] = 0.f;
            }
#pragma unroll
            for (int d = 0; d < 4; ++d) {
                const bf16x8 b0 = pack_acc<0>(S[d]), b1 = pack_acc<1>(S[d]);
#pragma unroll
                for (int rt = 0; rt < 2; ++rt) {
                    P1[rt] = MFMA32(LFRAG(GR_W + ((rt * 8 + 2 * d) * 64 + lane) * 16), b0, P1[rt]);     P2[rt] = MFMA32(LFRAG(GR_Q + ((rt * 8 + 2 * d) * 64 + lane) * 16), b0, P2[rt]);
                    P1[rt] = MFMA32(LFRAG(GR_W + ((rt * 8 + 2 * d + 1) * 64 + lane) * 16), b1, P1[rt]); P2[rt] = MFMA32(LFRAG(GR_Q + ((rt * 8 + 2 * d + 1) * 64 + lane) * 16), b1, P2[rt]);
                }
                __builtin_amdgcn_sched_barrier(0);
            }
            const bf16x8 bv0 = pack_acc<0>(P1[0]), bv1 = pack_acc<1>(P1[0]), bv2 = pack_acc<0>(P1[1]), bv3 = pack_acc<1>(P1[1]);
#pragma unroll
            for (int rt = 0; rt < 2; ++rt) {
                P2[rt] = MFMA32(LFRAG(GR_A + ((rt * 4 + 0) * 64 + lane) * 16), bv0, P2[rt]); P2[rt] = MFMA32(LFRAG(GR_A + ((rt * 4 + 1) * 64 + lane) * 16), bv1, P2[rt]);
                P2[rt] = MFMA32(LFRAG(GR_A + ((rt * 4 + 2) * 64 + lane) * 16), bv2, P2[rt]); P2[rt] = MFMA32(LFRAG(GR_A + ((rt * 4 + 3) * 64 + lane) * 16), bv3, P2[rt]);
                __builtin_amdgcn_sched_barrier(0);
            }
            {
                bf16* op = O16 + (size_t)(b * SEQ + c * 64) * 6144 + 2048 + vh * 128 + 32 * slab + r;
#pragma unroll
                for (int rt = 0; rt < 2; ++rt)
#pragma unroll
                    for (int i = 0; i < 16; ++i) op[(size_t)(32 * rt + crow_(i, h)) * 6144] = (bf16)(cvtpk(P2[rt][i], 0.f) & 0xffffu);
            }
#pragma unroll
            for (int d = 0; d < 4; ++d) {
#pragma unroll
                for (int i = 0; i < 16; ++i) S[d][i] *= dec;
                S[d] = MFMA32(LFRAG(GR_K + ((d * 4 + 0) * 64 + lane) * 16), bv0, S[d]); S[d] = MFMA32(LFRAG(GR_K + ((d * 4 + 1) * 64 + lane) * 16), bv1, S[d]);
                S[d] = MFMA32(LFRAG(GR_K + ((d * 4 + 2) * 64 + lane) * 16), bv2, S[d]); S[d] = MFMA32(LFRAG(GR_K + ((d * 4 + 3) * 64 + lane) * 16), bv3, S[d]);
                __builtin_amdgcn_sched_barrier(0);
            }
        }
    }
    if (wid < 4) {
        asm volatile("" : "+v"(lane)); const int r = lane & 31, h = lane >> 5;
        float* so = a.out() + O_GDP + (size_t)((b * 32 + vh) * 128) * 128 + 32 * slab + r;
#pragma unroll
        for (int d = 0; d < 4; ++d)
#pragma unroll
            for (int i = 0; i < 16; ++i) so[(size_t)(32 * d + crow_(i, h)) * 128] = S[d][i];
    }
    __syncthreads();
}
__device__ __forceinline__ void hgrn_seq_block(const PA& a, LAS unsigned char* lds, int u, int tid, int wid, int lane) {
    unsigned char* ws = a.ws();
    const int b = u >> 4, hd = u & 15, slab = wid;
    bf16* O16 = (bf16*)(ws + WS_O16);
    f32x16 S[4];
#pragma unroll
    for (int d = 0; d < 4; ++d)
#pragma unroll
        for (int i = 0; i < 16; ++i) S[d][i] = 0.f;
    for (int c = 0; c < 32; ++c) {
        const unsigned char* rec = ws + WS_HREC + (size_t)((b * 16 + hd) * 32 + c) * HREC_BYTES;
        stage_image<8>(lds, rec, HR_IMG, tid);
        asm volatile("" : "+v"(lane));
        const int r = lane & 31, h = lane >> 5;
        if (wid < 4) {
            f32x16 o[2];
#pragma unroll
            for (int rt = 0; rt < 2; ++rt)
#pragma unroll
                for (int i = 0; i < 16; ++i) o[rt][i] = 0.f;
#pragma unroll
            for (int d = 0; d < 4; ++d) {
                const bf16x8 b0 = pack_acc<0>(S[d]), b1 = pack_acc<1>(S[d]);
#pragma unroll
                for (int rt = 0; rt < 2; ++rt) { o[rt] = MFMA32(LFRAG(HR_Q + ((rt * 8 + 2 * d) * 64 + lane) * 16), b0, o[rt]); o[rt] = MFMA32(LFRAG(HR_Q + ((rt * 8 + 2 * d + 1) * 64 + lane) * 16), b1, o[rt]); }
                __builtin_amdgcn_sched_barrier(0);
            }
            const bf16x8 i0 = LFRAG(HR_I + ((slab * 4 + 0) * 64 + lane) * 16), i1 = LFRAG(HR_I + ((slab * 4 + 1) * 64 + lane) * 16), i2 = LFRAG(HR_I + ((slab * 4 + 2) * 64 + lane) * 16), i3 = LFRAG(HR_I + ((slab * 4 + 3) * 64 + lane) * 16);
#pragma unroll
            for (int rt = 0; rt < 2; ++rt) {
                o[rt] = MFMA32(LFRAG(HR_A + ((rt * 4 + 0) * 64 + lane) * 16), i0, o[rt]); o[rt] = MFMA32(LFRAG(HR_A + ((rt * 4 + 1) * 64 + lane) * 16), i1, o[rt]);
                o[rt] = MFMA32(LFRAG(HR_A + ((rt * 4 + 2) * 64 + lane) * 16), i2, o[rt]); o[rt] = MFMA32(LFRAG(HR_A + ((rt * 4 + 3) * 64 + lane) * 16), i3, o[rt]);
                __builtin_amdgcn_sched_barrier(0);
            }
            {
                bf16* op = O16 + (size_t)(b * SEQ + c * 64) * 6144 + hd * 128 + 32 * slab + r;
#pragma unroll
                for (int rt = 0; rt < 2; ++rt)
#pragma unroll
                    for (int i = 0; i < 16; ++i) op[(size_t)(32 * rt + crow_(i, h)) * 6144] = (bf16)(cvtpk(o[rt][i], 0.f) & 0xffffu);
            }
            const LAS float* dec = (const LAS float*)(lds + HR_DEC);
#pragma unroll
            for (int d = 0; d < 4; ++d) {
#pragma unroll
                for (int i4 = 0; i4 < 4; ++i4) { const f32x4 dv = *(const LAS f32x4*)(dec + 32 * d + 8 * i4 + 4 * h);
#pragma unroll
                    for (int e = 0; e < 4; ++e) S[d][4 * i4 + e] *= dv[e]; }
                S[d] = MFMA32(LFRAG(HR_K + ((d * 4 + 0) * 64 + lane) * 16), i0, S[d]); S[d] = MFMA32(LFRAG(HR_K + ((d * 4 + 1) * 64 + lane) * 16), i1, S[d]);
                S[d] = MFMA32(LFRAG(HR_K + ((d * 4 + 2) * 64 + lane) * 16), i2, S[d]); S[d] = MFMA32(LFRAG(HR_K + ((d * 4 + 3) * 64 + lane) * 16), i3, S[d]);
                __builtin_amdgcn_sched_barrier(0);
            }
        }
    }
    if (wid < 4) {
        asm volatile("" : "+v"(lane)); const int r = lane & 31, h = lane >> 5;
        float* so = a.out() + O_HGP + (size_t)((b * 16 + hd) * 128) * 128 + 32 * slab + r;
#pragma unroll
        for (int d = 0; d < 4; ++d)
#pragma unroll
            for (int i = 0; i < 16; ++i) so[(size_t)(32 * d + crow_(i, h)) * 128] = S[d][i];
    }
    __syncthreads();
}

#define XB_TMO      128
#define XB_XCNT(j)  (256  + 64 * (j))
#define XB_XSUB(j)  (1280 + 64 * (j))
#define XB_XGEN(j)  (2304 + 64 * (j))
#define XB_TOP      3328
#define XB_TOPGEN   3392
#define XCD_BAR_WORDS 3456
#define XB_SPIN_CAP (1u << 18)
__device__ __forceinline__ unsigned xb_ld(unsigned* p)              { return __hip_atomic_load(p, __ATOMIC_RELAXED, __HIP_MEMORY_SCOPE_AGENT); }
__device__ __forceinline__ unsigned xb_add(unsigned* p, unsigned v) { return __hip_atomic_fetch_add(p, v, __ATOMIC_RELAXED, __HIP_MEMORY_SCOPE_AGENT); }
__device__ __forceinline__ unsigned xb_xcc_id() { return (unsigned)__builtin_amdgcn_s_getreg((3 << 11) | 20) & 0xFu; }
#define XB_SPIN(cond, bar) do { unsigned _sp = 0; while (cond) { __builtin_amdgcn_s_sleep(1); \
    if ((++_sp & 255u) == 0u) { if (xb_ld(&(bar)[XB_TMO])) break; if (_sp > XB_SPIN_CAP) { atomicAdd(&(bar)[XB_TMO], 1u); break; } } } } while (0)
__device__ __forceinline__ void xcd_barrier_complete(unsigned* bar, unsigned x, unsigned G, unsigned& nloc, unsigned& nx) {
    unsigned sum, cnt, mine, sp = 0u;
    for (;;) {
        sum = 0u; cnt = 0u; mine = 0u;
#pragma unroll
        for (unsigned j = 0; j < 16; ++j) { const unsigned c = xb_ld(&bar[XB_XCNT(j)]); sum += c; cnt += (c > 0u) ? 1u : 0u; mine = (j == x) ? c : mine; }
        if (sum == G) break;
        __builtin_amdgcn_s_sleep(1);
        if ((++sp & 255u) == 0u) { if (xb_ld(&bar[XB_TMO])) break; if (sp > XB_SPIN_CAP) { atomicAdd(&bar[XB_TMO], 1u); break; } }
    }
    nloc = mine > 0u ? mine : 1u; nx = cnt > 0u ? cnt : 1u;
}
__device__ __forceinline__ void xcd_barrier(unsigned* bar, unsigned x, volatile LAS unsigned* st, int tid, unsigned G) {
    asm volatile("s_waitcnt vmcnt(0)" ::: "memory");
    __syncthreads();
    if (tid == 0) {
        __builtin_amdgcn_s_waitcnt(0);
        unsigned nloc = st[0], nx = st[1];
        if (nloc == 0u) { xcd_barrier_complete(bar, x, G, nloc, nx); st[0] = nloc; st[1] = nx; }
        const unsigned old = xb_add(&bar[XB_XSUB(x)], 1u);
        const unsigned gen = old / nloc;
        if (old + 1u == (gen + 1u) * nloc) {
            __builtin_amdgcn_fence(__ATOMIC_RELEASE, "agent");
            asm volatile("s_waitcnt vmcnt(0)" ::: "memory");
            const unsigned og = xb_add(&bar[XB_TOP], 1u);
            const unsigned tg = og / nx;
            if (og + 1u == (tg + 1u) * nx) xb_add(&bar[XB_TOPGEN], 1u);
            else XB_SPIN(xb_ld(&bar[XB_TOPGEN]) == tg, bar);
            __builtin_amdgcn_fence(__ATOMIC_ACQUIRE, "agent");
            xb_add(&bar[XB_XGEN(x)], 1u);
            asm volatile("s_waitcnt vmcnt(0)" ::: "memory");
        } else {
            XB_SPIN(xb_ld(&bar[XB_XGEN(x)]) == gen, bar);
            __builtin_amdgcn_fence(__ATOMIC_ACQUIRE, "agent");
            asm volatile("s_waitcnt vmcnt(0)" ::: "memory");
        }
    }
    __syncthreads();
}
constexpr int CW_WORK = 64;
constexpr int CW_BAR = 4096;
constexpr size_t CTL_ZERO_BYTES = 65536;
constexpr int LDS_ST_OFF = LDS_BYTES - 64;

__global__ void __launch_bounds__(NTHREADS, 2) fwd(Args args_unused) {
    extern __shared__ __attribute__((aligned(16))) unsigned char lds_raw[];
    LAS unsigned char* lds = (LAS unsigned char*)lds_raw;
    const int wid = __builtin_amdgcn_readfirstlane(threadIdx.x >> 6);
    const int G = gridDim.x, bx = blockIdx.x;
    const int vcu = (G % 8 == 0) ? (bx % 8) * (G / 8) + bx / 8 : bx;
    const int gw = vcu * NWAVES + wid, NGW = G * NWAVES;
    volatile LAS unsigned* bst = (volatile LAS unsigned*)(lds + LDS_ST_OFF);
    const unsigned xcc = xb_xcc_id();
    { const PA a0 = PA::get(); const int l0 = lane_id_(); if (wid == 0 && l0 < 2) bst[l0] = 0u;
      if (a0.ph_hi() - a0.ph_lo() > 1 && wid == 0 && l0 == 0) (void)xb_add((unsigned*)a0.ws() + CW_BAR + XB_XCNT(xcc), 1u); }
    __syncthreads();
#ifndef PH_MASK
#define PH_MASK 0xffff
#endif
#define IN(k) (((PH_MASK >> (k)) & 1) && ph_in(k))
#define SEAM(k) do { if (IN(k) && IN((k) + 1)) { if ((k) == 0) cg::this_grid().sync(); \
    else { const PA ab = PA::get(); xcd_barrier((unsigned*)ab.ws() + CW_BAR, xcc, bst, wid * 64 + lane_id_(), (unsigned)G); } } } while (0)

    if (IN(0)) { const PA a = PA::get(); unsigned char* ws = a.ws(); const int lane = lane_id_(), tid = wid * 64 + lane; (void)tid;
        for (int cb = vcu; cb < NADA / 64; cb += G) mod_item(a, lds, cb, tid, wid, lane);
        __syncthreads();
        LAS float* scr = (LAS float*)(lds + wid * 16384);
        constexpr int I0 = 32 * 770, I1 = 32 * 64, I2 = 64 * 64, I3 = 32 * 64, I4 = 32 * 256, I5 = 128 * 64, NIT = I0 + I1 + I2 + I3 + I4 + I5;
        bf16* BtIn = (bf16*)(ws + WS_BTIN); bf16* BtOut = (bf16*)(ws + WS_BTOUT); bf16* BtO = (bf16*)(ws + WS_BTO); bf16* BtUp = (bf16*)(ws + WS_BTUP); bf16* BtDn = (bf16*)(ws + WS_BTDN);
        for (int it = gw; it < NIT; it += NGW) {
            int r = it;
            if (r < I0) { const int kb = r / 770, nb = r % 770, n0 = nb * 32; const int nd = n0 < 20480 ? n0 : (n0 < 20544 ? n0 - 20480 + 24576 : n0 - 64);
                transpose_item(a.in(I_WIN), N_IN, BtIn, 2048, kb * 64, n0, nd, scr, lane); continue; } r -= I0;
            if (r < I1) { transpose_item(a.in(I_WOHG), 2048, BtOut, 6144, (r / 64) * 64, (r % 64) * 32, (r % 64) * 32, scr, lane); continue; } r -= I1;
            if (r < I2) { transpose_item(a.in(I_WOGD), 2048, BtOut + 2048, 6144, (r / 64) * 64, (r % 64) * 32, (r % 64) * 32, scr, lane); continue; } r -= I2;
            if (r < I3) { transpose_item(a.in(I_WO), 2048, BtO, 2048, (r / 64) * 64, (r % 64) * 32, (r % 64) * 32, scr, lane); continue; } r -= I3;
            if (r < I4) { transpose_item(a.in(I_WUP), 8192, BtUp, 2048, (r / 256) * 64, (r % 256) * 32, (r % 256) * 32, scr, lane); continue; } r -= I4;
            transpose_item(a.in(I_WDN), 2048, BtDn, 8192, (r / 64) * 64, (r % 64) * 32, (r % 64) * 32, scr, lane);
        }
        { u32x4* z = (u32x4*)(BtIn + (size_t)N_IN * 2048); const int nz = (N_INP - N_IN) * 2048 * 2 / 16;
          for (int i = vcu * NTHREADS + tid; i < nz; i += G * NTHREADS) z[i] = (u32x4){0u, 0u, 0u, 0u}; }
    }
    SEAM(0);
    if (IN(1)) { const PA a = PA::get(); unsigned char* ws = a.ws(); const int lane = lane_id_(), tid = wid * 64 + lane; (void)tid;
        const float* mod = (const float*)(ws + WS_MOD); const float* ng = a.in(I_NG); bf16* A1 = (bf16*)(ws + WS_A1);
        for (int row = gw; row < MROWS; row += NGW) {
            const f32x4* xr = (const f32x4*)xrow_ptr(a, row) + lane; const float* md = mod + (size_t)seq_of_row(row) * NADA;
            f32x4 v[8]; float ss = 0.f;
#pragma unroll
            for (int j = 0; j < 8; ++j) { v[j] = xr[64 * j]; ss += (v[j][0] * v[j][0] + v[j][1] * v[j][1]) + (v[j][2] * v[j][2] + v[j][3] * v[j][3]); }
            const float r = rsqrtf(wave_sum(ss) * (1.f / DM) + EPS);
            u32x2* o = (u32x2*)(A1 + (size_t)row * DM) + lane;
#pragma unroll
            for (int j = 0; j < 8; ++j) { const int c = 4 * lane + 256 * j; const f32x4 g = *(const f32x4*)(ng + c), sh = *(const f32x4*)(md + c), sc = *(const f32x4*)(md + 2048 + c);
                f32x4 y; _Pragma("unroll") for (int e = 0; e < 4; ++e) y[e] = v[j][e] * r * g[e] * (1.f + sc[e]) + sh[e];
                o[64 * j] = (u32x2){pk2(y[0], y[1]), pk2(y[2], y[3])}; }
        }
    }
    SEAM(1);
    if (IN(2)) { const PA a = PA::get(); unsigned char* ws = a.ws(); const int lane = lane_id_(), tid = wid * 64 + lane; (void)tid;
        pg8::Gemm g{(const bf16*)(ws + WS_A1), (const bf16*)(ws + WS_BTIN), 2048, 2048, 2048}; pg8::StaticOrder S; S.init(MROWS, N_INP, G, bx);
        EpiIn E{ws, a.in(I_LB), a.in(I_ALOG), a.in(I_DTB)};
        pg8::gemm_phase<EpiIn, pg8::StaticOrder, true, true>(lds, g, S, E, wid);
    }
    SEAM(2);
    if (IN(3)) { const PA a = PA::get(); unsigned char* ws = a.ws(); const int lane = lane_id_(), tid = wid * 64 + lane; (void)tid;
#ifndef NO_GP
        for (int u = bx; u < 2048; u += G) gdn_prep_unit(a, lds, u, tid, wid, lane);
#endif
#ifndef NO_HP
        for (int u = bx; u < 2048; u += G) hgrn_prep_unit(a, lds, u, tid, wid, lane);
#endif
        { const bf16* US = (const bf16*)(ws + WS_US); bf16* UCS = (bf16*)(ws + WS_UCS); const float* cw = a.in(I_CW); const float* cc = a.in(I_CC);
          for (int it = gw; it < 512 * 64; it += NGW) {
            const int row = it >> 6, g = it & 63, c = g * 128 + 2 * lane, t = row & 3, b = row >> 2;
            float x0 = 0.f, x1 = 0.f;
#pragma unroll
            for (int j = 0; j < 4; ++j) {
                const int tt = t - 3 + j; float u0, u1;
                if (tt >= 0) { const unsigned w = *(const unsigned*)(US + (size_t)(row - 3 + j) * CONVCH + c); u0 = bflo(w); u1 = bfhi(w); }
                else { const f32x2 w = *(const f32x2*)(cc + ((size_t)b * 3 + (3 + tt)) * CONVCH + c); u0 = w[0]; u1 = w[1]; }
                const f32x2 wj = *(const f32x2*)(cw + (size_t)j * CONVCH + c);
                x0 = fmaf(wj[0], u0, x0); x1 = fmaf(wj[1], u1, x1);
            }
            x0 = siluf_(x0); x1 = siluf_(x1);
            if (g < 32) { const float ss = wave_sum(x0 * x0 + x1 * x1); float r = rsqrtf(ss + EPS); if (g < 16) r *= 0.08838834764831845f; x0 *= r; x1 *= r; }
            *(unsigned*)(UCS + (size_t)row * CONVCH + c) = pk2(x0, x1);
          }
          const bf16* UPr = (const bf16*)(ws + WS_UP);
          for (int i = vcu * NTHREADS + tid; i < (12 + 384) * (CONVCH / 2); i += G * NTHREADS) {
            const int rr = i / (CONVCH / 2), c = (i % (CONVCH / 2)) * 2; const bf16* src; float* dst;
            if (rr < 12) { const int b = rr / 3, j = rr % 3; src = UPr + (size_t)(b * SEQ + SEQ - 3 + j) * CONVCH + c; dst = a.out() + O_CCP + (size_t)rr * CONVCH + c; }
            else { const int r2 = rr - 12, b = r2 / 3, j = r2 % 3; src = US + (size_t)(b * DSEQ + 1 + j) * CONVCH + c; dst = a.out() + O_CCS + (size_t)r2 * CONVCH + c; }
            const unsigned w = *(const unsigned*)src;
            *(f32x2*)dst = (f32x2){bflo(w), bfhi(w)};
          } }
    }
    SEAM(3);
    if (IN(4)) { const PA a = PA::get(); unsigned char* ws = a.ws(); const int lane = lane_id_(), tid = wid * 64 + lane; (void)tid;
#ifndef NO_GS
        if (bx < 128) gdn_seq_block(a, lds, bx, tid, wid, lane);
#endif
#ifndef NO_HS
        if (bx >= 128 && bx < 192) hgrn_seq_block(a, lds, bx - 128, tid, wid, lane);
#endif
        LAS float* wl = (LAS float*)(lds + wid * 4096);
        unsigned* ctr = (unsigned*)ws + CW_WORK;
        constexpr int NI_HS = 8192, NI_GS = 16384;
        for (;;) {
            const int ln = lane_id_();
            int it = 0; if (ln == 0) it = (int)atomicAdd(ctr, 1u);
            it = __builtin_amdgcn_readfirstlane(it);
            if (it >= NI_HS + NI_GS) break;
#ifndef NO_GI
            if (it < NI_GS) gdn_item(a, wl, it >> 7, (it >> 2) & 31, it & 3, ln);
#endif
#ifndef NO_HI
            if (it >= NI_GS) { const int r = it - NI_GS; hgrn_item(a, wl, r >> 6, (r >> 2) & 15, r & 3, ln); }
#endif
        }
    }
    SEAM(4);
    if (IN(5)) { const PA a = PA::get(); unsigned char* ws = a.ws(); const int lane = lane_id_(), tid = wid * 64 + lane; (void)tid;
        const bf16* O16 = (const bf16*)(ws + WS_O16); bf16* OA = (bf16*)(ws + WS_OA); const bf16* Gh = (const bf16*)(ws + WS_GH); const bf16* Gz = (const bf16*)(ws + WS_GZ);
        for (int it = gw; it < MROWS * 48; it += NGW) {
            const int row = it / 48, hd = it % 48; const size_t co = (size_t)row * 6144 + hd * 128 + 2 * lane;
            const unsigned ow = *(const unsigned*)(O16 + co); const float o0 = bflo(ow), o1 = bfhi(ow);
            const float r = rsqrtf(wave_sum(o0 * o0 + o1 * o1) * (1.f / 128.f) + EPS);
            const f32x2 g = *(const f32x2*)((hd < 16 ? a.in(I_HGN) : a.in(I_GDN)) + 2 * lane);
            const unsigned gt = hd < 16 ? *(const unsigned*)(Gh + (size_t)row * 2048 + hd * 128 + 2 * lane) : *(const unsigned*)(Gz + (size_t)row * 4096 + (hd - 16) * 128 + 2 * lane);
            *(unsigned*)(OA + co) = pk2(o0 * r * g[0] * bflo(gt), o1 * r * g[1] * bfhi(gt));
        }
    }
    SEAM(5);
    if (IN(6)) { const PA a = PA::get(); unsigned char* ws = a.ws(); const int lane = lane_id_(), tid = wid * 64 + lane; (void)tid;
        pg8::Gemm g{(const bf16*)(ws + WS_OA), (const bf16*)(ws + WS_BTOUT), 6144, 6144, 2048}; pg8::StaticOrder S; S.init(MROWS, 2048, G, bx);
        EpiOut1 E{(float*)(ws + WS_T1), (const bf16*)(ws + WS_SA)};
        pg8::gemm_phase<EpiOut1, pg8::StaticOrder, true, true>(lds, g, S, E, wid);
    }
    SEAM(6);
    if (IN(7)) { const PA a = PA::get(); unsigned char* ws = a.ws(); const int lane = lane_id_(), tid = wid * 64 + lane; (void)tid;
        pg8::Gemm g{(const bf16*)(ws + WS_OA) + 2048, (const bf16*)(ws + WS_BTOUT) + 2048, 6144, 6144, 4096}; pg8::StaticOrder S; S.init(MROWS, 2048, G, bx);
        EpiOut2 E{(const float*)(ws + WS_T1), (const bf16*)(ws + WS_SB), (bf16*)(ws + WS_MG)};
        pg8::gemm_phase<EpiOut2, pg8::StaticOrder, true, true>(lds, g, S, E, wid);
    }
    SEAM(7);
    if (IN(8)) { const PA a = PA::get(); unsigned char* ws = a.ws(); const int lane = lane_id_(), tid = wid * 64 + lane; (void)tid;
        pg8::Gemm g{(const bf16*)(ws + WS_MG), (const bf16*)(ws + WS_BTO), 2048, 2048, 2048}; pg8::StaticOrder S; S.init(MROWS, 2048, G, bx);
        EpiF32 E{(float*)(ws + WS_MIX), 2048};
        pg8::gemm_phase<EpiF32, pg8::StaticOrder, true, true>(lds, g, S, E, wid);
    }
    SEAM(8);
    if (IN(9)) { const PA a = PA::get(); unsigned char* ws = a.ws(); const int lane = lane_id_(), tid = wid * 64 + lane; (void)tid;
        const float* mod = (const float*)(ws + WS_MOD); const float* ng = a.in(I_NG); bf16* A1 = (bf16*)(ws + WS_A1); const float* MIX = (const float*)(ws + WS_MIX); float* H = (float*)(ws + WS_H);
        for (int row = gw; row < MROWS; row += NGW) {
            const f32x4* xr = (const f32x4*)xrow_ptr(a, row) + lane; const f32x4* mr = (const f32x4*)(MIX + (size_t)row * DM) + lane; const float* md = mod + (size_t)seq_of_row(row) * NADA;
            f32x4 v[8]; float ss = 0.f;
#pragma unroll
            for (int j = 0; j < 8; ++j) { v[j] = mr[64 * j]; ss += (v[j][0] * v[j][0] + v[j][1] * v[j][1]) + (v[j][2] * v[j][2] + v[j][3] * v[j][3]); }
            const float r1 = rsqrtf(wave_sum(ss) * (1.f / DM) + EPS);
            f32x4* ho = (f32x4*)(H + (size_t)row * DM) + lane; float s2 = 0.f;
#pragma unroll
            for (int j = 0; j < 8; ++j) { const int c = 4 * lane + 256 * j; const f32x4 g = *(const f32x4*)(ng + 2048 + c), g1 = *(const f32x4*)(md + 4096 + c), x = xr[64 * j];
                _Pragma("unroll") for (int e = 0; e < 4; ++e) { v[j][e] = x[e] + g1[e] * (v[j][e] * r1 * g[e]); s2 += v[j][e] * v[j][e]; }
                ho[64 * j] = v[j]; }
            const float r2 = rsqrtf(wave_sum(s2) * (1.f / DM) + EPS);
            u32x2* o = (u32x2*)(A1 + (size_t)row * DM) + lane;
#pragma unroll
            for (int j = 0; j < 8; ++j) { const int c = 4 * lane + 256 * j; const f32x4 g = *(const f32x4*)(ng + 4096 + c), sh = *(const f32x4*)(md + 6144 + c), sc = *(const f32x4*)(md + 8192 + c);
                f32x4 y; _Pragma("unroll") for (int e = 0; e < 4; ++e) y[e] = v[j][e] * r2 * g[e] * (1.f + sc[e]) + sh[e];
                o[64 * j] = (u32x2){pk2(y[0], y[1]), pk2(y[2], y[3])}; }
        }
    }
    SEAM(9);
    if (IN(10)) { const PA a = PA::get(); unsigned char* ws = a.ws(); const int lane = lane_id_(), tid = wid * 64 + lane; (void)tid;
        pg8::Gemm g{(const bf16*)(ws + WS_A1), (const bf16*)(ws + WS_BTUP), 2048, 2048, 2048}; pg8::StaticOrder S; S.init(MROWS, DFF, G, bx);
        EpiRelu2 E{(bf16*)(ws + WS_U2), DFF};
        pg8::gemm_phase<EpiRelu2, pg8::StaticOrder, true, true>(lds, g, S, E, wid);
    }
    SEAM(10);
    if (IN(11)) { const PA a = PA::get(); unsigned char* ws = a.ws(); const int lane = lane_id_(), tid = wid * 64 + lane; (void)tid;
        pg8::Gemm g{(const bf16*)(ws + WS_U2), (const bf16*)(ws + WS_BTDN), DFF, DFF, DFF}; pg8::StaticOrder S; S.init(MROWS, 2048, G, bx);
        EpiF32 E{(float*)(ws + WS_FF), 2048};
        pg8::gemm_phase<EpiF32, pg8::StaticOrder, true, true>(lds, g, S, E, wid);
    }
    SEAM(11);
    if (IN(12)) { const PA a = PA::get(); unsigned char* ws = a.ws(); const int lane = lane_id_(), tid = wid * 64 + lane; (void)tid;
        const float* mod = (const float*)(ws + WS_MOD); const float* ng = a.in(I_NG); const float* FF = (const float*)(ws + WS_FF); const float* H = (const float*)(ws + WS_H);
        for (int row = gw; row < MROWS; row += NGW) {
            const f32x4* fr_ = (const f32x4*)(FF + (size_t)row * DM) + lane; const f32x4* hr = (const f32x4*)(H + (size_t)row * DM) + lane; const float* md = mod + (size_t)seq_of_row(row) * NADA;
            f32x4 v[8]; float ss = 0.f;
#pragma unroll
            for (int j = 0; j < 8; ++j) { v[j] = fr_[64 * j]; ss += (v[j][0] * v[j][0] + v[j][1] * v[j][1]) + (v[j][2] * v[j][2] + v[j][3] * v[j][3]); }
            const float r = rsqrtf(wave_sum(ss) * (1.f / DM) + EPS);
            f32x4* yo = (f32x4*)(a.out() + O_Y + (size_t)row * DM) + lane;
#pragma unroll
            for (int j = 0; j < 8; ++j) { const int c = 4 * lane + 256 * j; const f32x4 g = *(const f32x4*)(ng + 6144 + c), g2 = *(const f32x4*)(md + 10240 + c), h = hr[64 * j];
                f32x4 y; _Pragma("unroll") for (int e = 0; e < 4; ++e) y[e] = h[e] + g2[e] * (v[j][e] * r * g[e]);
                yo[64 * j] = y; }
        }
    }
#undef IN
#undef SEAM
}

constexpr int N_PHASES = 13;
extern "C" void kernel_launch(void* const* d_in, const int* in_sizes, int n_in, void* d_out, int out_size, void* d_ws, size_t ws_size, hipStream_t stream) {
    static int grid = 0;
    if (grid == 0) {
        if (n_in != 22 || (size_t)out_size != O_END || ws_size < WS_END) { fprintf(stderr, "kernel_launch: unexpected shapes: n_in %d out %d ws %zu\n", n_in, out_size, ws_size); grid = -1; return; }
        int dev = 0, cus = 0, per_cu = 0;
        if (hipGetDevice(&dev) != hipSuccess || hipDeviceGetAttribute(&cus, hipDeviceAttributeMultiprocessorCount, dev) != hipSuccess) { grid = -1; return; }
        if (hipFuncSetAttribute((const void*)fwd, hipFuncAttributeMaxDynamicSharedMemorySize, LDS_BYTES) != hipSuccess) { fprintf(stderr, "kernel_launch: hipFuncSetAttribute failed\n"); grid = -1; return; }
        if (hipOccupancyMaxActiveBlocksPerMultiprocessor(&per_cu, (const void*)fwd, NTHREADS, LDS_BYTES) != hipSuccess || per_cu < 1) { fprintf(stderr, "kernel_launch: occupancy query says %d\n", per_cu); (void)hipGetLastError(); per_cu = 1; }
        grid = cus;
    }
    if (grid < 0) return;
    if (hipMemsetAsync(d_ws, 0, CTL_ZERO_BYTES, stream) != hipSuccess) { fprintf(stderr, "kernel_launch: memset failed\n"); return; }
    Args a{};
    for (int i = 0; i < 22; ++i) a.in[i] = (const float*)d_in[i];
    a.out = (float*)d_out; a.ws = (unsigned char*)d_ws;
#ifdef MULTI_LAUNCH
    for (int p = 0; p < N_PHASES; ++p) { a.ph_lo = p; a.ph_hi = p + 1; hipLaunchKernelGGL(fwd, dim3(grid), dim3(NTHREADS), LDS_BYTES, stream, a); }
#else
    a.ph_lo = 0; a.ph_hi = N_PHASES;
    void* args[] = {&a};
    hipError_t e = hipLaunchCooperativeKernel((const void*)fwd, dim3(grid), dim3(NTHREADS), args, LDS_BYTES, stream);
    if (e != hipSuccess) fprintf(stderr, "cooperative launch failed: %s (grid %d)\n", hipGetErrorString(e), grid);
#endif
}
```

Baseline: 3.169 ms.

## Vectorize conv and gated-norm passes, batch sample recurrence items, add rep-mask timing hooks

```diff
diff --git a/kernel.hip b/kernel.hip
--- a/kernel.hip
+++ b/kernel.hip
@@ -163,6 +163,10 @@
 typedef unsigned u32x4 __attribute__((ext_vector_type(4)));
 typedef unsigned u32x2 __attribute__((ext_vector_type(2)));
 
+#ifndef REP_MASK
+#define REP_MASK 0
+#endif
+#define NREP(k) (1 + ((REP_MASK >> (k)) & 1))
 constexpr int NWAVES = 8, NTHREADS = 512;
 constexpr int DM = 2048, MROWS = 8704, NPROMPT = 8192, NSEQ = 132, SEQ = 2048, DSEQ = 4;
 constexpr int N_IN = 24640, N_INP = 24832, CONVCH = 8192, DFF = 8192, NADA = 12288;
@@ -424,15 +428,11 @@
 
 __device__ __forceinline__ float ldg_agent(const float* p) { return __hip_atomic_load(p, __ATOMIC_RELAXED, __HIP_MEMORY_SCOPE_AGENT); }
 __device__ __forceinline__ float xhalf_sum(float v) { return v + __shfl_xor(v, 32); }
-__device__ __forceinline__ void hgrn_item(const PA& a, LAS float* wl, int b, int h, int quarter, int lane) {
+__device__ __forceinline__ void hgrn_item(const PA& a, LAS float* wl, int b, int h, int quarter, int lane, float (&S)[64]) {
     const bf16* Qh = (const bf16*)(a.ws() + WS_QHS); const float* F = (const float*)(a.ws() + WS_FS); const bf16* Ih = (const bf16*)(a.ws() + WS_IS);
     bf16* O16 = (bf16*)(a.ws() + WS_O16);
     const int c = lane & 31, hh = lane >> 5, dv = quarter * 32 + c;
     const unsigned sidx = (unsigned)((b * 16 + h) * 128 + 64 * hh) * 128u + dv;
-    float S[64];
-    { const float* s0 = a.in(I_SHG) + sidx;
-#pragma unroll
-        for (int j = 0; j < 64; ++j) S[j] = s0[j * 128]; }
     LAS float* qs = wl; LAS float* fs = wl + 128;
 #pragma unroll 1
     for (int t = 0; t < DSEQ; ++t) {
@@ -455,15 +455,11 @@
 #pragma unroll
     for (int j = 0; j < 64; ++j) so[j * 128] = S[j];
 }
-__device__ __forceinline__ void gdn_item(const PA& a, LAS float* wl, int b, int vh, int quarter, int lane) {
+__device__ __forceinline__ void gdn_item(const PA& a, LAS float* wl, int b, int vh, int quarter, int lane, float (&S)[64]) {
     const bf16* UC = (const bf16*)(a.ws() + WS_UCS); const float* BL = (const float*)(a.ws() + WS_BL);
     bf16* O16 = (bf16*)(a.ws() + WS_O16);
     const int c = lane & 31, hh = lane >> 5, dv = quarter * 32 + c, qh = vh >> 1;
     const unsigned sidx = (unsigned)((b * 32 + vh) * 128 + 64 * hh) * 128u + dv;
-    float S[64];
-    { const float* s0 = a.in(I_SGD) + sidx;
-#pragma unroll
-        for (int j = 0; j < 64; ++j) S[j] = s0[j * 128]; }
     LAS float* qs = wl; LAS float* ks = wl + 128;
 #pragma unroll 1
     for (int t = 0; t < DSEQ; ++t) {
@@ -532,7 +528,7 @@
     LAS bf16* XL = (LAS bf16*)(lds + GP_XL); LAS bf16* ATT = (LAS bf16*)(lds + GP_ATT);
     const int row0 = b * SEQ + c * 64;
     unsigned char* rec0 = ws + WS_GREC + (size_t)((b * 32 + 2 * qh) * 32 + c) * GREC_BYTES;
-    {
+    for (int r0_ = 0; r0_ < NREP(20); ++r0_) {
         const int t = tid >> 3, cg = tid & 7;
 #pragma unroll
         for (int m = 0; m < 2; ++m) {
@@ -622,7 +618,7 @@
     }
     __syncthreads(); asm volatile("" : "+v"(tid), "+v"(lane));
     float att[16];
-    {
+    for (int r2_ = 0; r2_ < NREP(23); ++r2_) {
         const int vhh = tid >> 8, e = tid & 255;
         const LAS float* bet = BG + vhh * 64; const LAS float* gam = BG + 256 + vhh * 64;
 #pragma unroll
@@ -654,9 +650,9 @@
         for (int n = 0; n < 16; ++n) { const int idx = e + 256 * n, t = idx >> 6, s = idx & 63; ATT[(vhh * 64 + t) * GP_TST + s] = (bf16)(cvtpk(att[n], 0.f) & 0xffffu); }
     }
     float X[64];
-#pragma unroll
-    for (int i = 0; i < 64; ++i) X[i] = 0.f;
-    {
+    for (int r3_ = 0; r3_ < NREP(21); ++r3_) {
+#pragma unroll
+        for (int i = 0; i < 64; ++i) X[i] = 0.f;
         const int vhh = tid >> 8, cc = tid & 255;
         const LAS float* bet = BG + vhh * 64; const LAS float* eg = BG + 384 + vhh * 64;
         const LAS bf16* src = (cc < 128) ? (VS + vhh * (64 * GP_ST) + cc) : (KS + (cc - 128));
@@ -687,7 +683,7 @@
         for (int t = 0; t < 64; ++t) XL[(vhh * 64 + t) * GP_XST + cc] = (bf16)(cvtpk(X[t] * sg, 0.f) & 0xffffu);
     }
     __syncthreads(); asm volatile("" : "+v"(tid), "+v"(lane));
-    {
+    for (int r4_ = 0; r4_ < NREP(22); ++r4_) {
 #pragma unroll
         for (int n = 0; n < 4; ++n) {
             const int task = tid + 512 * n, vh2 = task >> 10, f = (task >> 6) & 15, l = task & 63, rt = f >> 3, kt = f & 7, r = l & 31, h = l >> 5;
@@ -1015,7 +1011,8 @@
 #define SEAM(k) do { if (IN(k) && IN((k) + 1)) { if ((k) == 0) cg::this_grid().sync(); \
     else { const PA ab = PA::get(); xcd_barrier((unsigned*)ab.ws() + CW_BAR, xcc, bst, wid * 64 + lane_id_(), (unsigned)G); } } } while (0)
 
-    if (IN(0)) { const PA a = PA::get(); unsigned char* ws = a.ws(); const int lane = lane_id_(), tid = wid * 64 + lane; (void)tid;
+    if (IN(0)) for (int rep_ = 0; rep_ < NREP(0); ++rep_) { if (rep_) { const PA ab = PA::get(); xcd_barrier((unsigned*)ab.ws() + CW_BAR, xcc, bst, wid * 64 + lane_id_(), (unsigned)G); }
+        const PA a = PA::get(); unsigned char* ws = a.ws(); const int lane = lane_id_(), tid = wid * 64 + lane; (void)tid;
         for (int cb = vcu; cb < NADA / 64; cb += G) mod_item(a, lds, cb, tid, wid, lane);
         __syncthreads();
         LAS float* scr = (LAS float*)(lds + wid * 16384);
@@ -1035,7 +1032,8 @@
           for (int i = vcu * NTHREADS + tid; i < nz; i += G * NTHREADS) z[i] = (u32x4){0u, 0u, 0u, 0u}; }
     }
     SEAM(0);
-    if (IN(1)) { const PA a = PA::get(); unsigned char* ws = a.ws(); const int lane = lane_id_(), tid = wid * 64 + lane; (void)tid;
+    if (IN(1)) for (int rep_ = 0; rep_ < NREP(1); ++rep_) { if (rep_) { const PA ab = PA::get(); xcd_barrier((unsigned*)ab.ws() + CW_BAR, xcc, bst, wid * 64 + lane_id_(), (unsigned)G); }
+        const PA a = PA::get(); unsigned char* ws = a.ws(); const int lane = lane_id_(), tid = wid * 64 + lane; (void)tid;
         const float* mod = (const float*)(ws + WS_MOD); const float* ng = a.in(I_NG); bf16* A1 = (bf16*)(ws + WS_A1);
         for (int row = gw; row < MROWS; row += NGW) {
             const f32x4* xr = (const f32x4*)xrow_ptr(a, row) + lane; const float* md = mod + (size_t)seq_of_row(row) * NADA;
@@ -1051,100 +1049,147 @@
         }
     }
     SEAM(1);
-    if (IN(2)) { const PA a = PA::get(); unsigned char* ws = a.ws(); const int lane = lane_id_(), tid = wid * 64 + lane; (void)tid;
+    if (IN(2)) for (int rep_ = 0; rep_ < NREP(2); ++rep_) { if (rep_) { const PA ab = PA::get(); xcd_barrier((unsigned*)ab.ws() + CW_BAR, xcc, bst, wid * 64 + lane_id_(), (unsigned)G); }
+        const PA a = PA::get(); unsigned char* ws = a.ws(); const int lane = lane_id_(), tid = wid * 64 + lane; (void)tid;
         pg8::Gemm g{(const bf16*)(ws + WS_A1), (const bf16*)(ws + WS_BTIN), 2048, 2048, 2048}; pg8::StaticOrder S; S.init(MROWS, N_INP, G, bx);
         EpiIn E{ws, a.in(I_LB), a.in(I_ALOG), a.in(I_DTB)};
         pg8::gemm_phase<EpiIn, pg8::StaticOrder, true, true>(lds, g, S, E, wid);
     }
     SEAM(2);
-    if (IN(3)) { const PA a = PA::get(); unsigned char* ws = a.ws(); const int lane = lane_id_(), tid = wid * 64 + lane; (void)tid;
+    if (IN(3)) for (int rep_ = 0; rep_ < NREP(3); ++rep_) { if (rep_) { const PA ab = PA::get(); xcd_barrier((unsigned*)ab.ws() + CW_BAR, xcc, bst, wid * 64 + lane_id_(), (unsigned)G); }
+        const PA a = PA::get(); unsigned char* ws = a.ws(); const int lane = lane_id_(), tid = wid * 64 + lane; (void)tid;
 #ifndef NO_GP
-        for (int u = bx; u < 2048; u += G) gdn_prep_unit(a, lds, u, tid, wid, lane);
+        for (int rr_ = 0; rr_ < NREP(16); ++rr_) for (int u = bx; u < 2048; u += G) gdn_prep_unit(a, lds, u, tid, wid, lane);
 #endif
 #ifndef NO_HP
-        for (int u = bx; u < 2048; u += G) hgrn_prep_unit(a, lds, u, tid, wid, lane);
+        for (int rr_ = 0; rr_ < NREP(17); ++rr_) for (int u = bx; u < 2048; u += G) hgrn_prep_unit(a, lds, u, tid, wid, lane);
 #endif
         { const bf16* US = (const bf16*)(ws + WS_US); bf16* UCS = (bf16*)(ws + WS_UCS); const float* cw = a.in(I_CW); const float* cc = a.in(I_CC);
-          for (int it = gw; it < 512 * 64; it += NGW) {
-            const int row = it >> 6, g = it & 63, c = g * 128 + 2 * lane, t = row & 3, b = row >> 2;
-            float x0 = 0.f, x1 = 0.f;
+          for (int it = gw; it < 512 * 16; it += NGW) {
+            const int row = it >> 4, g = it & 15, c = g * 512 + 8 * lane, t = row & 3, b = row >> 2;
+            float x[8];
+#pragma unroll
+            for (int e = 0; e < 8; ++e) x[e] = 0.f;
 #pragma unroll
             for (int j = 0; j < 4; ++j) {
-                const int tt = t - 3 + j; float u0, u1;
-                if (tt >= 0) { const unsigned w = *(const unsigned*)(US + (size_t)(row - 3 + j) * CONVCH + c); u0 = bflo(w); u1 = bfhi(w); }
-                else { const f32x2 w = *(const f32x2*)(cc + ((size_t)b * 3 + (3 + tt)) * CONVCH + c); u0 = w[0]; u1 = w[1]; }
-                const f32x2 wj = *(const f32x2*)(cw + (size_t)j * CONVCH + c);
-                x0 = fmaf(wj[0], u0, x0); x1 = fmaf(wj[1], u1, x1);
-            }
-            x0 = siluf_(x0); x1 = siluf_(x1);
-            if (g < 32) { const float ss = wave_sum(x0 * x0 + x1 * x1); float r = rsqrtf(ss + EPS); if (g < 16) r *= 0.08838834764831845f; x0 *= r; x1 *= r; }
-            *(unsigned*)(UCS + (size_t)row * CONVCH + c) = pk2(x0, x1);
+                const int tt = t - 3 + j; float u[8];
+                if (tt >= 0) { const u32x4 w = *(const u32x4*)(US + (size_t)(row - 3 + j) * CONVCH + c);
+                    u[0] = bflo(w.x); u[1] = bfhi(w.x); u[2] = bflo(w.y); u[3] = bfhi(w.y); u[4] = bflo(w.z); u[5] = bfhi(w.z); u[6] = bflo(w.w); u[7] = bfhi(w.w); }
+                else { const f32x4* cp = (const f32x4*)(cc + ((size_t)b * 3 + (3 + tt)) * CONVCH + c); const f32x4 w0 = cp[0], w1 = cp[1];
+                    u[0] = w0[0]; u[1] = w0[1]; u[2] = w0[2]; u[3] = w0[3]; u[4] = w1[0]; u[5] = w1[1]; u[6] = w1[2]; u[7] = w1[3]; }
+                const f32x4* wp = (const f32x4*)(cw + (size_t)j * CONVCH + c); const f32x4 c0 = wp[0], c1 = wp[1];
+                x[0] = fmaf(c0[0], u[0], x[0]); x[1] = fmaf(c0[1], u[1], x[1]); x[2] = fmaf(c0[2], u[2], x[2]); x[3] = fmaf(c0[3], u[3], x[3]);
+                x[4] = fmaf(c1[0], u[4], x[4]); x[5] = fmaf(c1[1], u[5], x[5]); x[6] = fmaf(c1[2], u[6], x[6]); x[7] = fmaf(c1[3], u[7], x[7]);
+            }
+            float ss = 0.f;
+#pragma unroll
+            for (int e = 0; e < 8; ++e) { x[e] = siluf_(x[e]); ss = fmaf(x[e], x[e], ss); }
+            if (g < 8) { ss += __shfl_xor(ss, 1); ss += __shfl_xor(ss, 2); ss += __shfl_xor(ss, 4); ss += __shfl_xor(ss, 8);
+                float r = rsqrtf(ss + EPS); if (g < 4) r *= 0.08838834764831845f;
+#pragma unroll
+                for (int e = 0; e < 8; ++e) x[e] *= r; }
+            *(u32x4*)(UCS + (size_t)row * CONVCH + c) = (u32x4){pk2(x[0], x[1]), pk2(x[2], x[3]), pk2(x[4], x[5]), pk2(x[6], x[7])};
           }
           const bf16* UPr = (const bf16*)(ws + WS_UP);
-          for (int i = vcu * NTHREADS + tid; i < (12 + 384) * (CONVCH / 2); i += G * NTHREADS) {
-            const int rr = i / (CONVCH / 2), c = (i % (CONVCH / 2)) * 2; const bf16* src; float* dst;
+          for (int i = vcu * NTHREADS + tid; i < (12 + 384) * (CONVCH / 8); i += G * NTHREADS) {
+            const int rr = i / (CONVCH / 8), c = (i % (CONVCH / 8)) * 8; const bf16* src; float* dst;
             if (rr < 12) { const int b = rr / 3, j = rr % 3; src = UPr + (size_t)(b * SEQ + SEQ - 3 + j) * CONVCH + c; dst = a.out() + O_CCP + (size_t)rr * CONVCH + c; }
             else { const int r2 = rr - 12, b = r2 / 3, j = r2 % 3; src = US + (size_t)(b * DSEQ + 1 + j) * CONVCH + c; dst = a.out() + O_CCS + (size_t)r2 * CONVCH + c; }
-            const unsigned w = *(const unsigned*)src;
-            *(f32x2*)dst = (f32x2){bflo(w), bfhi(w)};
+            const u32x4 w = *(const u32x4*)src;
+            ((f32x4*)dst)[0] = (f32x4){bflo(w.x), bfhi(w.x), bflo(w.y), bfhi(w.y)}; ((f32x4*)dst)[1] = (f32x4){bflo(w.z), bfhi(w.z), bflo(w.w), bfhi(w.w)};
           } }
     }
     SEAM(3);
-    if (IN(4)) { const PA a = PA::get(); unsigned char* ws = a.ws(); const int lane = lane_id_(), tid = wid * 64 + lane; (void)tid;
+    if (IN(4)) for (int rep_ = 0; rep_ < NREP(4); ++rep_) { if (rep_) { const PA ab = PA::get(); xcd_barrier((unsigned*)ab.ws() + CW_BAR, xcc, bst, wid * 64 + lane_id_(), (unsigned)G); }
+        const PA a = PA::get(); unsigned char* ws = a.ws(); const int lane = lane_id_(), tid = wid * 64 + lane; (void)tid;
+        for (int rr_ = 0; rr_ < NREP(19); ++rr_) {
 #ifndef NO_GS
         if (bx < 128) gdn_seq_block(a, lds, bx, tid, wid, lane);
 #endif
 #ifndef NO_HS
         if (bx >= 128 && bx < 192) hgrn_seq_block(a, lds, bx - 128, tid, wid, lane);
 #endif
+        }
         LAS float* wl = (LAS float*)(lds + wid * 4096);
-        unsigned* ctr = (unsigned*)ws + CW_WORK;
+        unsigned* ctr = (unsigned*)ws + CW_WORK + rep_;
         constexpr int NI_HS = 8192, NI_GS = 16384;
-        for (;;) {
-            const int ln = lane_id_();
-            int it = 0; if (ln == 0) it = (int)atomicAdd(ctr, 1u);
-            it = __builtin_amdgcn_readfirstlane(it);
-            if (it >= NI_HS + NI_GS) break;
-#ifndef NO_GI
-            if (it < NI_GS) gdn_item(a, wl, it >> 7, (it >> 2) & 31, it & 3, ln);
-#endif
-#ifndef NO_HI
-            if (it >= NI_GS) { const int r = it - NI_GS; hgrn_item(a, wl, r >> 6, (r >> 2) & 15, r & 3, ln); }
-#endif
-        }
+#define SAMPLE_LOAD(itv, SS) do { const int ln_ = lane_id_(); const bool gd_ = (itv) < NI_GS; const int r_ = gd_ ? (itv) : (itv) - NI_GS; \
+            const float* s0_ = (gd_ ? a.in(I_SGD) : a.in(I_SHG)) + (size_t)(((r_ >> 2) * 128 + 64 * (ln_ >> 5)) * 128 + 32 * (r_ & 3) + (ln_ & 31)); \
+            _Pragma("unroll") for (int j = 0; j < 64; ++j) SS[j] = s0_[j * 128]; } while (0)
+#define SAMPLE_RUN(itv, SS) do { const int ln = lane_id_(); if ((itv) < NI_GS) gdn_item(a, wl, (itv) >> 7, ((itv) >> 2) & 31, (itv) & 3, ln, SS); \
+            else { const int r = (itv) - NI_GS; hgrn_item(a, wl, r >> 6, (r >> 2) & 15, r & 3, ln, SS); } } while (0)
+        {
+            volatile LAS int* tk = (volatile LAS int*)(lds + LDS_ST_OFF + 16);
+            for (;;) {
+                __syncthreads();
+                if (wid == 0 && lane_id_() == 0) tk[0] = (int)atomicAdd(ctr, 16u);
+                __syncthreads();
+                const int base = __builtin_amdgcn_readfirstlane(tk[0]);
+                if (base >= NI_HS + NI_GS) break;
+                const int i0 = base + 2 * wid, i1 = i0 + 1;
+                float Sa[64], Sb[64];
+                SAMPLE_LOAD(i0, Sa); SAMPLE_LOAD(i1, Sb);
+                SAMPLE_RUN(i0, Sa);
+                SAMPLE_RUN(i1, Sb);
+            }
+        }
+#undef SAMPLE_RUN
+#undef SAMPLE_LOAD
     }
     SEAM(4);
-    if (IN(5)) { const PA a = PA::get(); unsigned char* ws = a.ws(); const int lane = lane_id_(), tid = wid * 64 + lane; (void)tid;
+    if (IN(5)) for (int rep_ = 0; rep_ < NREP(5); ++rep_) { if (rep_) { const PA ab = PA::get(); xcd_barrier((unsigned*)ab.ws() + CW_BAR, xcc, bst, wid * 64 + lane_id_(), (unsigned)G); }
+        const PA a = PA::get(); unsigned char* ws = a.ws(); const int lane = lane_id_(), tid = wid * 64 + lane; (void)tid;
         const bf16* O16 = (const bf16*)(ws + WS_O16); bf16* OA = (bf16*)(ws + WS_OA); const bf16* Gh = (const bf16*)(ws + WS_GH); const bf16* Gz = (const bf16*)(ws + WS_GZ);
-        for (int it = gw; it < MROWS * 48; it += NGW) {
-            const int row = it / 48, hd = it % 48; const size_t co = (size_t)row * 6144 + hd * 128 + 2 * lane;
-            const unsigned ow = *(const unsigned*)(O16 + co); const float o0 = bflo(ow), o1 = bfhi(ow);
-            const float r = rsqrtf(wave_sum(o0 * o0 + o1 * o1) * (1.f / 128.f) + EPS);
-            const f32x2 g = *(const f32x2*)((hd < 16 ? a.in(I_HGN) : a.in(I_GDN)) + 2 * lane);
-            const unsigned gt = hd < 16 ? *(const unsigned*)(Gh + (size_t)row * 2048 + hd * 128 + 2 * lane) : *(const unsigned*)(Gz + (size_t)row * 4096 + (hd - 16) * 128 + 2 * lane);
-            *(unsigned*)(OA + co) = pk2(o0 * r * g[0] * bflo(gt), o1 * r * g[1] * bfhi(gt));
+        for (int row = gw; row < MROWS; row += NGW) {
+            const u32x4* op = (const u32x4*)(O16 + (size_t)row * 6144) + lane; u32x4* dp = (u32x4*)(OA + (size_t)row * 6144) + lane;
+            const u32x4* ghp = (const u32x4*)(Gh + (size_t)row * 2048) + lane; const u32x4* gzp = (const u32x4*)(Gz + (size_t)row * 4096) + lane;
+#pragma unroll
+            for (int kg = 0; kg < 3; ++kg) {
+                u32x4 ov[4], gv[4];
+#pragma unroll
+                for (int k4 = 0; k4 < 4; ++k4) { const int k = 4 * kg + k4; ov[k4] = op[64 * k]; gv[k4] = kg == 0 ? ghp[64 * k] : gzp[64 * (k - 4)]; }
+                const f32x4* np = (const f32x4*)((kg == 0 ? a.in(I_HGN) : a.in(I_GDN)) + 8 * (lane & 15)); const f32x4 n0 = np[0], n1 = np[1];
+#pragma unroll
+                for (int k4 = 0; k4 < 4; ++k4) {
+                    const int k = 4 * kg + k4;
+                    float o[8] = {bflo(ov[k4].x), bfhi(ov[k4].x), bflo(ov[k4].y), bfhi(ov[k4].y), bflo(ov[k4].z), bfhi(ov[k4].z), bflo(ov[k4].w), bfhi(ov[k4].w)};
+                    const float g[8] = {bflo(gv[k4].x), bfhi(gv[k4].x), bflo(gv[k4].y), bfhi(gv[k4].y), bflo(gv[k4].z), bfhi(gv[k4].z), bflo(gv[k4].w), bfhi(gv[k4].w)};
+                    float ss = 0.f;
+#pragma unroll
+                    for (int e = 0; e < 8; ++e) ss = fmaf(o[e], o[e], ss);
+                    ss += __shfl_xor(ss, 1); ss += __shfl_xor(ss, 2); ss += __shfl_xor(ss, 4); ss += __shfl_xor(ss, 8);
+                    const float r = rsqrtf(ss * (1.f / 128.f) + EPS);
+                    dp[64 * k] = (u32x4){pk2(o[0] * r * n0[0] * g[0], o[1] * r * n0[1] * g[1]), pk2(o[2] * r * n0[2] * g[2], o[3] * r * n0[3] * g[3]),
+                                         pk2(o[4] * r * n1[0] * g[4], o[5] * r * n1[1] * g[5]), pk2(o[6] * r * n1[2] * g[6], o[7] * r * n1[3] * g[7])};
+                }
+                asm volatile("" ::: "memory");
+            }
         }
     }
     SEAM(5);
-    if (IN(6)) { const PA a = PA::get(); unsigned char* ws = a.ws(); const int lane = lane_id_(), tid = wid * 64 + lane; (void)tid;
+    if (IN(6)) for (int rep_ = 0; rep_ < NREP(6); ++rep_) { if (rep_) { const PA ab = PA::get(); xcd_barrier((unsigned*)ab.ws() + CW_BAR, xcc, bst, wid * 64 + lane_id_(), (unsigned)G); }
+        const PA a = PA::get(); unsigned char* ws = a.ws(); const int lane = lane_id_(), tid = wid * 64 + lane; (void)tid;
         pg8::Gemm g{(const bf16*)(ws + WS_OA), (const bf16*)(ws + WS_BTOUT), 6144, 6144, 2048}; pg8::StaticOrder S; S.init(MROWS, 2048, G, bx);
         EpiOut1 E{(float*)(ws + WS_T1), (const bf16*)(ws + WS_SA)};
         pg8::gemm_phase<EpiOut1, pg8::StaticOrder, true, true>(lds, g, S, E, wid);
     }
     SEAM(6);
-    if (IN(7)) { const PA a = PA::get(); unsigned char* ws = a.ws(); const int lane = lane_id_(), tid = wid * 64 + lane; (void)tid;
+    if (IN(7)) for (int rep_ = 0; rep_ < NREP(7); ++rep_) { if (rep_) { const PA ab = PA::get(); xcd_barrier((unsigned*)ab.ws() + CW_BAR, xcc, bst, wid * 64 + lane_id_(), (unsigned)G); }
+        const PA a = PA::get(); unsigned char* ws = a.ws(); const int lane = lane_id_(), tid = wid * 64 + lane; (void)tid;
         pg8::Gemm g{(const bf16*)(ws + WS_OA) + 2048, (const bf16*)(ws + WS_BTOUT) + 2048, 6144, 6144, 4096}; pg8::StaticOrder S; S.init(MROWS, 2048, G, bx);
         EpiOut2 E{(const float*)(ws + WS_T1), (const bf16*)(ws + WS_SB), (bf16*)(ws + WS_MG)};
         pg8::gemm_phase<EpiOut2, pg8::StaticOrder, true, true>(lds, g, S, E, wid);
     }
     SEAM(7);
-    if (IN(8)) { const PA a = PA::get(); unsigned char* ws = a.ws(); const int lane = lane_id_(), tid = wid * 64 + lane; (void)tid;
+    if (IN(8)) for (int rep_ = 0; rep_ < NREP(8); ++rep_) { if (rep_) { const PA ab = PA::get(); xcd_barrier((unsigned*)ab.ws() + CW_BAR, xcc, bst, wid * 64 + lane_id_(), (unsigned)G); }
+        const PA a = PA::get(); unsigned char* ws = a.ws(); const int lane = lane_id_(), tid = wid * 64 + lane; (void)tid;
         pg8::Gemm g{(const bf16*)(ws + WS_MG), (const bf16*)(ws + WS_BTO), 2048, 2048, 2048}; pg8::StaticOrder S; S.init(MROWS, 2048, G, bx);
         EpiF32 E{(float*)(ws + WS_MIX), 2048};
         pg8::gemm_phase<EpiF32, pg8::StaticOrder, true, true>(lds, g, S, E, wid);
     }
     SEAM(8);
-    if (IN(9)) { const PA a = PA::get(); unsigned char* ws = a.ws(); const int lane = lane_id_(), tid = wid * 64 + lane; (void)tid;
+    if (IN(9)) for (int rep_ = 0; rep_ < NREP(9); ++rep_) { if (rep_) { const PA ab = PA::get(); xcd_barrier((unsigned*)ab.ws() + CW_BAR, xcc, bst, wid * 64 + lane_id_(), (unsigned)G); }
+        const PA a = PA::get(); unsigned char* ws = a.ws(); const int lane = lane_id_(), tid = wid * 64 + lane; (void)tid;
         const float* mod = (const float*)(ws + WS_MOD); const float* ng = a.in(I_NG); bf16* A1 = (bf16*)(ws + WS_A1); const float* MIX = (const float*)(ws + WS_MIX); float* H = (float*)(ws + WS_H);
         for (int row = gw; row < MROWS; row += NGW) {
             const f32x4* xr = (const f32x4*)xrow_ptr(a, row) + lane; const f32x4* mr = (const f32x4*)(MIX + (size_t)row * DM) + lane; const float* md = mod + (size_t)seq_of_row(row) * NADA;
@@ -1166,19 +1211,22 @@
         }
     }
     SEAM(9);
-    if (IN(10)) { const PA a = PA::get(); unsigned char* ws = a.ws(); const int lane = lane_id_(), tid = wid * 64 + lane; (void)tid;
+    if (IN(10)) for (int rep_ = 0; rep_ < NREP(10); ++rep_) { if (rep_) { const PA ab = PA::get(); xcd_barrier((unsigned*)ab.ws() + CW_BAR, xcc, bst, wid * 64 + lane_id_(), (unsigned)G); }
+        const PA a = PA::get(); unsigned char* ws = a.ws(); const int lane = lane_id_(), tid = wid * 64 + lane; (void)tid;
         pg8::Gemm g{(const bf16*)(ws + WS_A1), (const bf16*)(ws + WS_BTUP), 2048, 2048, 2048}; pg8::StaticOrder S; S.init(MROWS, DFF, G, bx);
         EpiRelu2 E{(bf16*)(ws + WS_U2), DFF};
         pg8::gemm_phase<EpiRelu2, pg8::StaticOrder, true, true>(lds, g, S, E, wid);
     }
     SEAM(10);
-    if (IN(11)) { const PA a = PA::get(); unsigned char* ws = a.ws(); const int lane = lane_id_(), tid = wid * 64 + lane; (void)tid;
+    if (IN(11)) for (int rep_ = 0; rep_ < NREP(11); ++rep_) { if (rep_) { const PA ab = PA::get(); xcd_barrier((unsigned*)ab.ws() + CW_BAR, xcc, bst, wid * 64 + lane_id_(), (unsigned)G); }
+        const PA a = PA::get(); unsigned char* ws = a.ws(); const int lane = lane_id_(), tid = wid * 64 + lane; (void)tid;
         pg8::Gemm g{(const bf16*)(ws + WS_U2), (const bf16*)(ws + WS_BTDN), DFF, DFF, DFF}; pg8::StaticOrder S; S.init(MROWS, 2048, G, bx);
         EpiF32 E{(float*)(ws + WS_FF), 2048};
         pg8::gemm_phase<EpiF32, pg8::StaticOrder, true, true>(lds, g, S, E, wid);
     }
     SEAM(11);
-    if (IN(12)) { const PA a = PA::get(); unsigned char* ws = a.ws(); const int lane = lane_id_(), tid = wid * 64 + lane; (void)tid;
+    if (IN(12)) for (int rep_ = 0; rep_ < NREP(12); ++rep_) { if (rep_) { const PA ab = PA::get(); xcd_barrier((unsigned*)ab.ws() + CW_BAR, xcc, bst, wid * 64 + lane_id_(), (unsigned)G); }
+        const PA a = PA::get(); unsigned char* ws = a.ws(); const int lane = lane_id_(), tid = wid * 64 + lane; (void)tid;
         const float* mod = (const float*)(ws + WS_MOD); const float* ng = a.in(I_NG); const float* FF = (const float*)(ws + WS_FF); const float* H = (const float*)(ws + WS_H);
         for (int row = gw; row < MROWS; row += NGW) {
             const f32x4* fr_ = (const f32x4*)(FF + (size_t)row * DM) + lane; const f32x4* hr = (const f32x4*)(H + (size_t)row * DM) + lane; const float* md = mod + (size_t)seq_of_row(row) * NADA;
```

Result: faster. 2.905 ms (-8.3%).
